# Performance work log

Measured on AMD Instinct MI355X. Metric: run time of the kernel, lower is better.

The kernel has to match this reference:

```python
"""Hybrid chunk-causal streaming encoder: one inference step for two request groups sharing weights.

Layers: even layers = retention (A) + HGRN2 (B) as parallel head groups behind one combined input
projection and one output projection; odd layers = RWKV-7 time mixing (C). Every layer is followed by a
squared-ReLU MLP. Pre-RMSNorm with adaLN shift/scale/gate from a per-sequence conditioning vector.

Inputs:
  x_prompt (BATCH, SEQ, D_MODEL), x_sample (DEC_BATCH, DEC_SEQ, D_MODEL)
  state_ret   (N_AB_LAYERS, DEC_BATCH, RET_HEADS, RET_DK, RET_DV)   retention matrix state
  state_hgrn  (N_AB_LAYERS, DEC_BATCH, HG_HEADS, HG_DK, HG_DV)      HGRN2 expanded state
  state_wkv   (N_C_LAYERS, DEC_BATCH, RW_HEADS, RW_N, RW_N)         RWKV-7 state (value x key)
  state_shift (N_C_LAYERS, DEC_BATCH, D_MODEL)                      RWKV-7 token-shift row
  c_prompt (BATCH, D_MODEL), c_sample (DEC_BATCH, D_MODEL), then weights.
Output tuple:
  (y_prompt (BATCH,SEQ,D), y_sample (DEC_BATCH,DEC_SEQ,D),
   ret_prompt (N_AB,BATCH,..), ret_sample (N_AB,DEC_BATCH,..),
   hgrn_prompt, hgrn_sample, wkv_prompt, wkv_sample, shift_prompt, shift_sample)
"""
import jax, jax.numpy as jnp
from jax import lax
import numpy as np

D_MODEL = 1024
BATCH = 1
SEQ = 16384
DEPTH = 4
DEC_BATCH = 32
DEC_SEQ = 32
PAST_LEN = 2048

CHUNK = 64
D_FF = 4 * D_MODEL
N_AB_LAYERS = (DEPTH + 1) // 2
N_C_LAYERS = DEPTH // 2
RET_HEADS = 4
RET_DK = D_MODEL // 16
RET_DV = D_MODEL // 8
ROPE_BASE = 10000.0
HG_HEADS = 4
HG_DK = D_MODEL // 8
HG_DV = D_MODEL // 8
AB_IN = 2 * RET_HEADS * RET_DK + 2 * RET_HEADS * RET_DV + 2 * HG_HEADS * HG_DK + 2 * HG_HEADS * HG_DV
AB_OUT = RET_HEADS * RET_DV + HG_HEADS * HG_DV
RW_N = 64
RW_HEADS = D_MODEL // RW_N
RW_DECAY_LORA = 64
RW_AAA_LORA = 64
RW_MV_LORA = 32
RW_GATE_LORA = 160
NORM_EPS = 1e-6
RW_LN_EPS = 64e-5


def _rmsnorm(x, g):
    xf = x.astype(jnp.float32)
    y = xf * lax.rsqrt(jnp.mean(xf * xf, -1, keepdims=True) + NORM_EPS)
    return (y * g.astype(jnp.float32)).astype(x.dtype)


def _head_rms(o):
    return o * lax.rsqrt(jnp.mean(o * o, -1, keepdims=True) + NORM_EPS)


def _rotary(x, pos):
    half = x.shape[-1] // 2
    inv = ROPE_BASE ** (-jnp.arange(half, dtype=jnp.float32) / half)
    ang = pos[:, None] * inv[None, :]
    cos = jnp.cos(ang)[None, :, None, :]
    sin = jnp.sin(ang)[None, :, None, :]
    x1, x2 = x[..., :half], x[..., half:]
    return jnp.concatenate([x1 * cos - x2 * sin, x1 * sin + x2 * cos], -1)


def _chunked_scan(step, s0, *seqs):
    b, t = seqs[0].shape[:2]
    l = min(t, CHUNK)
    n = t // l
    blocks = tuple(jnp.moveaxis(a.reshape((b, n, l) + a.shape[2:]), 1, 0) for a in seqs)
    s, out = lax.scan(lambda s, xs: step(s, *xs), s0, blocks)
    out = jnp.moveaxis(out, 0, 1)
    return out.reshape((b, t) + out.shape[3:]), s


def _retention_step(s, q, k, v):
    l = q.shape[1]
    log_g = jnp.log1p(-jnp.exp2(-5.0 - jnp.arange(RET_HEADS, dtype=jnp.float32)))
    idx = jnp.arange(l, dtype=jnp.float32)
    rel = idx[:, None] - idx[None, :]
    dmat = jnp.exp(jnp.where(rel[None] >= 0, rel[None] * log_g[:, None, None], -jnp.inf))
    scores = jnp.einsum('bihd,bjhd->bhij', q, k) * dmat
    inner = jnp.einsum('bhij,bjhe->bihe', scores, v)
    cross = jnp.einsum('bihd,bhde->bihe', q, s) * jnp.exp((idx[:, None] + 1.0) * log_g[None, :])[None, :, :, None]
    k_dec = k * jnp.exp((l - 1.0 - idx)[:, None] * log_g[None, :])[None, :, :, None]
    s_new = jnp.exp(l * log_g)[None, :, None, None] * s + jnp.einsum('bjhd,bjhe->bhde', k_dec, v)
    return s_new, inner + cross


def _hgrn2_step(s, q, k, v, log_f):
    l = q.shape[1]
    b = jnp.cumsum(log_f, axis=1)
    causal = jnp.tril(jnp.ones((l, l), dtype=bool))
    diff = b[:, :, None] - b[:, None, :]
    decay = jnp.exp(jnp.where(causal[None, :, :, None, None], diff, -jnp.inf))
    attn = jnp.einsum('bihc,bjhc,bijhc->bhij', q, k, decay)
    inner = jnp.einsum('bhij,bjhe->bihe', attn, v)
    cross = jnp.einsum('bihc,bhce->bihe', q * jnp.exp(b), s)
    b_last = b[:, -1:]
    s_new = jnp.exp(b_last[:, 0])[..., None] * s + jnp.einsum('bjhc,bjhe->bhce', k * jnp.exp(b_last - b), v)
    return s_new, inner + cross


def _mix_ab(h, pos, s_ret, s_hg, w_in, lb, hg_g, w_out):
    f32 = jnp.float32
    bsz, t, _ = h.shape
    z = (h @ w_in).astype(f32)
    widths = [RET_HEADS * RET_DK] * 2 + [RET_HEADS * RET_DV] * 2 + [HG_HEADS * HG_DK] * 2 + [HG_HEADS * HG_DV] * 2
    cuts = [int(c) for c in np.cumsum(widths)[:-1]]
    q_a, k_a, v_a, g_a, q_b, f_b, i_b, g_b = jnp.split(z, cuts, axis=-1)
    q = _rotary(q_a.reshape(bsz, t, RET_HEADS, RET_DK), pos) * (RET_DK ** -0.5)
    k = _rotary(k_a.reshape(bsz, t, RET_HEADS, RET_DK), pos)
    v = v_a.reshape(bsz, t, RET_HEADS, RET_DV)
    o_a, s_ret = _chunked_scan(_retention_step, s_ret.astype(f32), q, k, v)
    o_a = _head_rms(o_a).reshape(bsz, t, -1) * jax.nn.silu(g_a)
    lb = lb.reshape(HG_HEADS, HG_DK)
    zf = f_b.reshape(bsz, t, HG_HEADS, HG_DK)
    log_f = jnp.logaddexp(jnp.log(lb), jnp.log1p(-lb) + jax.nn.log_sigmoid(zf))
    k_b = (1.0 - lb) * jax.nn.sigmoid(-zf)
    q_h = jax.nn.silu(q_b).reshape(bsz, t, HG_HEADS, HG_DK)
    v_h = i_b.reshape(bsz, t, HG_HEADS, HG_DV)
    o_b, s_hg = _chunked_scan(_hgrn2_step, s_hg.astype(f32), q_h, k_b, v_h, log_f)
    o_b = (_head_rms(o_b) * hg_g.astype(f32)).reshape(bsz, t, -1) * jax.nn.sigmoid(g_b)
    out = jnp.concatenate([o_a, o_b], -1).astype(h.dtype) @ w_out
    return out, s_ret, s_hg


def _mix_rwkv(h, shift, s_wkv, v_first, vres, mu, w_rkv, w0, w1, w2, a0, a1, a2, g1, g2, k_k, k_a, r_k, ln_g, ln_b, w_out):
    f32 = jnp.float32
    bsz, t, d = h.shape
    prev = jnp.concatenate([shift[:, None].astype(h.dtype), h[:, :-1]], axis=1)
    xx = prev - h
    xr, xw, xk, xv, xa, xg = [h + xx * mu[i] for i in range(6)]
    r = (xr @ w_rkv[0]).astype(f32)
    k = (xk @ w_rkv[1]).astype(f32)
    v = (xv @ w_rkv[2]).astype(f32)
    if vres is None:
        v_first = v
    else:
        v0, v1, v2 = vres
        v = v + (v_first - v) * jax.nn.sigmoid((v0 + (xv @ v1) @ v2).astype(f32))
    w = -jax.nn.softplus(-(w0 + jnp.tanh(xw @ w1) @ w2).astype(f32)) - 0.5
    decay = jnp.exp(-jnp.exp(w))
    a = jax.nn.sigmoid((a0 + (xa @ a1) @ a2).astype(f32))
    g = jax.nn.sigmoid(xg @ g1) @ g2
    heads = lambda u: u.reshape(bsz, t, RW_HEADS, RW_N)
    kk = heads(k * k_k)
    kk = kk / jnp.maximum(jnp.sqrt(jnp.sum(kk * kk, -1, keepdims=True)), 1e-12)
    k_h = heads(k * (1.0 + (a - 1.0) * k_a))
    r_h, v_h, w_h, a_h = heads(r), heads(v), heads(decay), heads(a)

    def step(s, inp):
        r_t, w_t, k_t, v_t, kk_t, a_t = inp
        sa = jnp.einsum('bhij,bhj->bhi', s, -kk_t)
        s = s * w_t[:, :, None, :] + sa[..., None] * (kk_t * a_t)[:, :, None, :] + v_t[..., None] * k_t[:, :, None, :]
        return s, jnp.einsum('bhij,bhj->bhi', s, r_t)

    tm = lambda u: jnp.moveaxis(u, 1, 0)
    s_wkv, y = lax.scan(step, s_wkv.astype(f32), tuple(tm(u) for u in (r_h, w_h, k_h, v_h, kk, a_h)))
    y = tm(y)
    mean = jnp.mean(y, -1, keepdims=True)
    var = jnp.mean(jnp.square(y - mean), -1, keepdims=True)
    y = ((y - mean) * lax.rsqrt(var + RW_LN_EPS)).reshape(bsz, t, d) * ln_g + ln_b
    y = y + (jnp.sum(r_h * k_h * r_k, -1, keepdims=True) * v_h).reshape(bsz, t, d)
    out = (y * g).astype(h.dtype) @ w_out
    return out, s_wkv, h[:, -1], v_first


def _trunk(x, c, pos, s_ret, s_hg, s_wkv, s_shift, W):
    lb_all = jnp.cumsum(jax.nn.softmax(W['hg_lb'].astype(jnp.float32), axis=0), axis=0)
    lb_all = lb_all - lb_all[:1]
    cond = jax.nn.silu(c)
    new_ret, new_hg, new_wkv, new_shift = [], [], [], []
    v_first = None
    for layer in range(DEPTH):
        mod = cond @ W['mod_w'][layer] + W['mod_b'][layer]
        sh1, sc1, gt1, sh2, sc2, gt2 = [u[:, None] for u in jnp.split(mod, 6, axis=-1)]
        hmix = _rmsnorm(x, W['norm_mix_g'][layer]) * (1.0 + sc1) + sh1
        m = layer // 2
        if layer % 2 == 0:
            out, r_s, h_s = _mix_ab(hmix, pos, s_ret[m], s_hg[m], W['ab_w_in'][m], lb_all[m], W['hg_norm_g'][m], W['ab_w_out'][m])
            new_ret.append(r_s)
            new_hg.append(h_s)
        else:
            vres = None if m == 0 else (W['rw_v0'][m - 1], W['rw_v1'][m - 1], W['rw_v2'][m - 1])
            out, w_s, sh_s, v_first = _mix_rwkv(hmix, s_shift[m], s_wkv[m], v_first, vres, W['rw_mu'][m], W['rw_w_rkv'][m], W['rw_w0'][m], W['rw_w1'][m], W['rw_w2'][m], W['rw_a0'][m], W['rw_a1'][m], W['rw_a2'][m], W['rw_g1'][m], W['rw_g2'][m], W['rw_k_k'][m], W['rw_k_a'][m], W['rw_r_k'][m], W['rw_ln_g'][m], W['rw_ln_b'][m], W['rw_w_out'][m])
            new_wkv.append(w_s)
            new_shift.append(sh_s)
        x = x + gt1 * out
        hmlp = _rmsnorm(x, W['norm_mlp_g'][layer]) * (1.0 + sc2) + sh2
        x = x + gt2 * (jnp.square(jax.nn.relu(hmlp @ W['mlp_w1'][layer])) @ W['mlp_w2'][layer])
    y = _rmsnorm(x, W['final_g'])
    return (y, jnp.stack(new_ret).astype(s_ret.dtype), jnp.stack(new_hg).astype(s_hg.dtype),
            jnp.stack(new_wkv).astype(s_wkv.dtype), jnp.stack(new_shift).astype(s_shift.dtype))


def setup_inputs(seed: int = 0) -> dict:
    key = jax.random.key(seed)
    ks = iter(jax.random.split(key, 64))
    f32 = jnp.float32

    def nrm(shape, scale):
        return scale * jax.random.normal(next(ks), shape, f32)

    def uni(shape, lo, hi):
        return jax.random.uniform(next(ks), shape, f32, lo, hi)

    d = D_MODEL
    return {
        'x_prompt': nrm((BATCH, SEQ, d), 1.0),
        'x_sample': nrm((DEC_BATCH, DEC_SEQ, d), 1.0),
        'state_ret': nrm((N_AB_LAYERS, DEC_BATCH, RET_HEADS, RET_DK, RET_DV), 0.5),
        'state_hgrn': nrm((N_AB_LAYERS, DEC_BATCH, HG_HEADS, HG_DK, HG_DV), 0.5),
        'state_wkv': nrm((N_C_LAYERS, DEC_BATCH, RW_HEADS, RW_N, RW_N), 0.3),
        'state_shift': nrm((N_C_LAYERS, DEC_BATCH, d), 1.0),
        'c_prompt': nrm((BATCH, d), 1.0),
        'c_sample': nrm((DEC_BATCH, d), 1.0),
        'mod_w': nrm((DEPTH, d, 6 * d), 0.5 * d ** -0.5),
        'mod_b': nrm((DEPTH, 6 * d), 0.02),
        'norm_mix_g': 1.0 + nrm((DEPTH, d), 0.05),
        'norm_mlp_g': 1.0 + nrm((DEPTH, d), 0.05),
        'final_g': 1.0 + nrm((d,), 0.05),
        'mlp_w1': nrm((DEPTH, d, D_FF), d ** -0.5),
        'mlp_w2': nrm((DEPTH, D_FF, d), D_FF ** -0.5),
        'ab_w_in': nrm((N_AB_LAYERS, d, AB_IN), d ** -0.5),
        'ab_w_out': nrm((N_AB_LAYERS, AB_OUT, d), AB_OUT ** -0.5),
        'hg_lb': nrm((N_AB_LAYERS, HG_HEADS * HG_DK), 1.0),
        'hg_norm_g': 1.0 + nrm((N_AB_LAYERS, HG_DV), 0.05),
        'rw_mu': uni((N_C_LAYERS, 6, d), 0.0, 1.0),
        'rw_w_rkv': nrm((N_C_LAYERS, 3, d, d), d ** -0.5),
        'rw_w0': uni((N_C_LAYERS, d), -4.0, 0.5),
        'rw_w1': nrm((N_C_LAYERS, d, RW_DECAY_LORA), d ** -0.5),
        'rw_w2': nrm((N_C_LAYERS, RW_DECAY_LORA, d), 0.1 * RW_DECAY_LORA ** -0.5),
        'rw_a0': nrm((N_C_LAYERS, d), 0.5),
        'rw_a1': nrm((N_C_LAYERS, d, RW_AAA_LORA), d ** -0.5),
        'rw_a2': nrm((N_C_LAYERS, RW_AAA_LORA, d), 0.1 * RW_AAA_LORA ** -0.5),
        'rw_v0': 1.0 + nrm((N_C_LAYERS - 1, d), 0.1),
        'rw_v1': nrm((N_C_LAYERS - 1, d, RW_MV_LORA), d ** -0.5),
        'rw_v2': nrm((N_C_LAYERS - 1, RW_MV_LORA, d), 0.1 * RW_MV_LORA ** -0.5),
        'rw_g1': nrm((N_C_LAYERS, d, RW_GATE_LORA), d ** -0.5),
        'rw_g2': nrm((N_C_LAYERS, RW_GATE_LORA, d), RW_GATE_LORA ** -0.5),
        'rw_k_k': 0.85 + nrm((N_C_LAYERS, d), 0.05),
        'rw_k_a': 1.0 + nrm((N_C_LAYERS, d), 0.05),
        'rw_r_k': nrm((N_C_LAYERS, RW_HEADS, RW_N), 0.1),
        'rw_ln_g': 1.0 + nrm((N_C_LAYERS, d), 0.05),
        'rw_ln_b': nrm((N_C_LAYERS, d), 0.02),
        'rw_w_out': nrm((N_C_LAYERS, d, d), d ** -0.5),
    }


def reference(x_prompt, x_sample, state_ret, state_hgrn, state_wkv, state_shift, c_prompt, c_sample,
              mod_w, mod_b, norm_mix_g, norm_mlp_g, final_g, mlp_w1, mlp_w2, ab_w_in, ab_w_out, hg_lb, hg_norm_g,
              rw_mu, rw_w_rkv, rw_w0, rw_w1, rw_w2, rw_a0, rw_a1, rw_a2, rw_v0, rw_v1, rw_v2, rw_g1, rw_g2,
              rw_k_k, rw_k_a, rw_r_k, rw_ln_g, rw_ln_b, rw_w_out):
    W = dict(mod_w=mod_w, mod_b=mod_b, norm_mix_g=norm_mix_g, norm_mlp_g=norm_mlp_g, final_g=final_g,
             mlp_w1=mlp_w1, mlp_w2=mlp_w2, ab_w_in=ab_w_in, ab_w_out=ab_w_out, hg_lb=hg_lb, hg_norm_g=hg_norm_g,
             rw_mu=rw_mu, rw_w_rkv=rw_w_rkv, rw_w0=rw_w0, rw_w1=rw_w1, rw_w2=rw_w2, rw_a0=rw_a0, rw_a1=rw_a1,
             rw_a2=rw_a2, rw_v0=rw_v0, rw_v1=rw_v1, rw_v2=rw_v2, rw_g1=rw_g1, rw_g2=rw_g2, rw_k_k=rw_k_k,
             rw_k_a=rw_k_a, rw_r_k=rw_r_k, rw_ln_g=rw_ln_g, rw_ln_b=rw_ln_b, rw_w_out=rw_w_out)
    f32 = jnp.float32
    bp = x_prompt.shape[0]
    dt = x_prompt.dtype
    pos_p = jnp.arange(x_prompt.shape[1], dtype=f32)
    pos_s = PAST_LEN + jnp.arange(x_sample.shape[1], dtype=f32)
    z_ret = jnp.zeros((N_AB_LAYERS, bp, RET_HEADS, RET_DK, RET_DV), dt)
    z_hg = jnp.zeros((N_AB_LAYERS, bp, HG_HEADS, HG_DK, HG_DV), dt)
    z_wkv = jnp.zeros((N_C_LAYERS, bp, RW_HEADS, RW_N, RW_N), dt)
    z_sh = jnp.zeros((N_C_LAYERS, bp, D_MODEL), dt)
    y_p, ret_p, hg_p, wkv_p, sh_p = _trunk(x_prompt, c_prompt, pos_p, z_ret, z_hg, z_wkv, z_sh, W)
    y_s, ret_s, hg_s, wkv_s, sh_s = _trunk(x_sample, c_sample, pos_s, state_ret, state_hgrn, state_wkv, state_shift, W)
    return (y_p, y_s, ret_p, ret_s, hg_p, hg_s, wkv_p, wkv_s, sh_p, sh_s)
```

## Files before the change

### kernel.hip

```cpp
#include <hip/hip_runtime.h>
#include <cstdio>
#include <cstdint>

#define LAS __attribute__((address_space(3)))
#define GAS __attribute__((address_space(1)))
typedef unsigned short bf16_t;
typedef short bf16x8 __attribute__((ext_vector_type(8)));
typedef float f32x4 __attribute__((ext_vector_type(4)));
typedef float f32x2 __attribute__((ext_vector_type(2)));
typedef unsigned u32x4 __attribute__((ext_vector_type(4)));
typedef unsigned u32x2 __attribute__((ext_vector_type(2)));

#ifndef LOCAL_SKIP
#define LOCAL_SKIP 0
#endif
constexpr int D = 1024, MP = 16384, MS = 1024, M = MP + MS, NSEQ = 33, DFF = 4096, ABIN = 3584;
constexpr int NCHUNK = 288;
constexpr int SLOT_E = 4 * 8192 + 4 * 16384;
constexpr float NORM_EPS = 1e-6f, RW_LN_EPS = 64e-5f;

constexpr size_t MiB = 1u << 20;
constexpr size_t WS_CTL = 0, WS_MOD = 1 * MiB, ZERO_BYTES = 65536;
constexpr size_t WS_ROPE = 5 * MiB;
constexpr size_t WS_ARENA = 10 * MiB;
constexpr size_t AR_W1 = 0, AR_W2 = 8 * MiB, AR_WIN = 16 * MiB, AR_WOUT = 23 * MiB, AR_WC1 = 16 * MiB, AR_WC2 = 32 * MiB, AR_WO = 34 * MiB;
constexpr size_t WS_VFIRST = 46 * MiB;
constexpr size_t WS_XN0 = 80 * MiB, WS_XN = WS_XN0 + 2048;
constexpr size_t WS_PREVS = 115 * MiB;
constexpr size_t WS_R1 = 118 * MiB;
constexpr size_t WS_Z = WS_R1, WS_STATE = WS_R1 + 120 * MiB, WS_DEC = WS_R1 + 174 * MiB;
constexpr size_t WS_H = WS_R1;
constexpr size_t WS_RKV = WS_R1, WS_LO = WS_R1 + 102 * MiB, WS_WLOG = WS_R1 + 136 * MiB, WS_G = WS_R1 + 170 * MiB;
constexpr size_t WS_TST = WS_R1 + 102 * MiB;
constexpr size_t WS_REC = WS_R1 + 204 * MiB, WS_BON = WS_R1 + 269 * MiB;
constexpr int REC_B = 16640;
constexpr size_t WS_END = WS_R1 + 271 * MiB;

__device__ const double ROPE_REV[32] = {0.15915494309189535, 0.11934937021124886, 0.089499401608891013, 0.067115083005227255, 0.050329212104487035, 0.037741584717419771, 0.028302195830623399, 0.02122365276477766, 0.015915494309189534, 0.011934937021124886, 0.0089499401608891024, 0.0067115083005227253, 0.0050329212104487037, 0.0037741584717419772, 0.0028302195830623399, 0.0021223652764777662, 0.0015915494309189536, 0.0011934937021124885, 0.00089499401608891024, 0.0006711508300522726, 0.00050329212104487033, 0.00037741584717419774, 0.00028302195830623395, 0.00021223652764777661, 0.00015915494309189535, 0.00011934937021124886, 8.9499401608891018e-05, 6.7115083005227254e-05, 5.0329212104487035e-05, 3.7741584717419777e-05, 2.8302195830623396e-05, 2.1223652764777659e-05};

__device__ __forceinline__ unsigned f2bf(float f) { unsigned u = __builtin_bit_cast(unsigned, f); return (u + 0x7fffu + ((u >> 16) & 1u)) >> 16; }
typedef __bf16 bf16x2_t __attribute__((ext_vector_type(2)));
__device__ __forceinline__ unsigned pk2(float lo, float hi) { const f32x2 v = {lo, hi}; const bf16x2_t b = __builtin_convertvector(v, bf16x2_t); return __builtin_bit_cast(unsigned, b); }
__device__ __forceinline__ float bf2f(unsigned short b) { return __builtin_bit_cast(float, (unsigned)b << 16); }
__device__ __forceinline__ float bflo(unsigned w) { return __builtin_bit_cast(float, w << 16); }
__device__ __forceinline__ float bfhi(unsigned w) { return __builtin_bit_cast(float, w & 0xffff0000u); }
__device__ __forceinline__ float sigmoidf_(float x) { return 1.f / (1.f + __expf(-x)); }
__device__ __forceinline__ float siluf_(float x) { return x / (1.f + __expf(-x)); }
__device__ __forceinline__ float wave_sum(float v) {
#pragma unroll
    for (int o = 1; o < 64; o <<= 1) v += __shfl_xor(v, o);
    return v;
}
__device__ __forceinline__ int otid() { int t = threadIdx.x; asm volatile("" : "+v"(t)); return t; }
__device__ __forceinline__ int seq_of_row(int r) { return r < MP ? 0 : 1 + ((r - MP) >> 5); }
#define LDS_WAIT() asm volatile("s_waitcnt lgkmcnt(0)" ::: "memory")
#define VM_WAIT() asm volatile("s_waitcnt vmcnt(0)" ::: "memory")

namespace pg8 {
constexpr int BM = 256, BK = 64, HALF = 128, HTB = HALF * BK * 2, STAGE_BYTES = 8 * HTB, NXCD = 8, WGM = 8;
__host__ __device__ __forceinline__ int lds_byte(int r, int c) { const int st = (r >> 4) * 2 + (c >> 5), rr = r & 15, cc = c & 31, ob = rr * 64 + cc * 2; return st * 1024 + (ob ^ (((ob >> 9) & 1) << 5)); }
__host__ __device__ __forceinline__ void stage_rc(int b, int& R, int& C) { const int st = b / 1024, sb = b % 1024, swz = sb ^ (((sb >> 9) & 1) << 5); R = (st >> 1) * 16 + swz / 64; C = (st & 1) * 32 + (swz % 64) / 2; }
__host__ __device__ __forceinline__ int perm32(int rho) { const int n = rho >> 4, i = rho & 15; return 8 * (i >> 2) + 4 * n + (i & 3); }

struct Unit { int pm, pn; };
template <int LDA_, int LDB_, int K_, int GSHIFT_, int GSTRIDE_, int KSPLIT_, int DELTAP_> struct Geo {
    static constexpr int LDA = LDA_, LDB = LDB_, K = K_, GSHIFT = GSHIFT_, GSTRIDE = GSTRIDE_, KSPLIT = KSPLIT_, DELTAP = DELTAP_;
};
template <class GC> struct Gemm {
    const bf16_t* A; const bf16_t* Bt; const bf16_t* A2s;
    __device__ __forceinline__ const char* a_base(const Unit& u) const { return (const char*)(A + (size_t)u.pm * BM * GC::LDA + (size_t)(u.pn >> GC::GSHIFT) * GC::GSTRIDE); }
    __device__ __forceinline__ long a_delta(const Unit& u) const {
        if constexpr (GC::KSPLIT >= GC::K / BK) return 0;
        else { if (u.pm < 64) return (long)GC::DELTAP;
            return (long)((const char*)(A2s + (size_t)(u.pm - 64) * BM * GC::LDA) - a_base(u)) - (long)GC::KSPLIT * BK * 2; }
    }
};
struct StaticOrder {
    int nM, nN, nwg, G, c;
    __host__ __device__ void init(int M_, int N_, int G_, int c_) { nM = M_ / BM; nN = N_ / BM; nwg = nM * nN; G = G_; c = c_; }
    __host__ __device__ bool next(int i, Unit& u) const {
        const long L = (long)i * G + c; if (L >= nwg) return false;
        int wgid = (int)L; { const int q = nwg / NXCD, r = nwg % NXCD, xcd = wgid % NXCD, off = wgid / NXCD; wgid = (xcd < r ? xcd * (q + 1) : r * (q + 1) + (xcd - r) * q) + off; }
        const int nig = WGM * nN, gid = wgid / nig, fm = gid * WGM, gsz = (nM - fm) < WGM ? (nM - fm) : WGM;
        u.pm = fm + ((wgid % nig) % gsz); u.pn = (wgid % nig) / gsz; return true;
    }
};
__device__ __forceinline__ unsigned cvt_pk_bf16(float lo, float hi) { return pk2(lo, hi); }

template <class Epi, class Sched, class GC, bool ALIGN_EPI = false, bool SP2 = false>
__device__ __forceinline__ void gemm_phase(LAS unsigned char* lds, const Gemm<GC> g, const Sched& S, const Epi& E) {
    const int tid = otid(), wid = __builtin_amdgcn_readfirstlane(tid >> 6), lane = tid & 63, wr = wid >> 2, wc = wid & 3, fr = lane & 15, fq = lane >> 4;
    constexpr int K = GC::K, nt = K / BK, ksplit = GC::KSPLIT;
    unsigned voffA[2], voffB[2];
#pragma unroll
    for (int i = 0; i < 2; ++i) { int R, C; stage_rc(tid * 16 + i * 8192, R, C); const int Rb = Epi::PERM ? ((R & ~31) + perm32(R & 31)) : R;
        voffA[i] = (unsigned)(R * GC::LDA + C) * 2u; voffB[i] = (unsigned)(Rb * GC::LDB + C) * 2u; }
    constexpr size_t kstep = (size_t)(BK * 2);
    constexpr size_t hstepA = (size_t)HALF * GC::LDA * 2, hstepB = (size_t)HALF * GC::LDB * 2;
    constexpr size_t tstepB = 2 * hstepB;
    const unsigned ldsw = (unsigned)wid * 1024u;
    const int aoff = lds_byte(wr * 64 + fr, fq * 8), boff = lds_byte(wc * 32 + fr, fq * 8);
#define PG8_SA(b, h) (((b) * 2 + (h)) * HTB)
#define PG8_SB(b, h) ((4 + (b) * 2 + (h)) * HTB)
#define PG8_STAGE(bufoff, gbase, voff) do { _Pragma("unroll") for (int _i = 0; _i < 2; ++_i) \
        __builtin_amdgcn_global_load_lds((const unsigned*)((const char*)(gbase) + (voff)[_i]), (LAS unsigned*)(lds + (bufoff) + ldsw + _i * 8192), 16, 0, 0); } while (0)
#define PG8_LDA(dst, b, h) do { _Pragma("unroll") for (int m = 0; m < 4; ++m) _Pragma("unroll") for (int k = 0; k < 2; ++k) dst[m][k] = *(const LAS bf16x8*)(lds + PG8_SA(b, h) + aoff + m * 2048 + k * 1024); } while (0)
#define PG8_LDB(dst, b, h) do { _Pragma("unroll") for (int n = 0; n < 2; ++n) _Pragma("unroll") for (int k = 0; k < 2; ++k) dst[n][k] = *(const LAS bf16x8*)(lds + PG8_SB(b, h) + boff + n * 2048 + k * 1024); } while (0)
#define PG8_MMA(ai, bj, At, Bt) do { __builtin_amdgcn_s_setprio(1); _Pragma("unroll") for (int m = 0; m < 4; ++m) _Pragma("unroll") for (int n = 0; n < 2; ++n) _Pragma("unroll") for (int k = 0; k < 2; ++k) \
        acc[ai][bj][m][n] = __builtin_amdgcn_mfma_f32_16x16x32_bf16(Bt[n][k], At[m][k], acc[ai][bj][m][n], 0, 0, 0); __builtin_amdgcn_s_setprio(0); } while (0)
#define PG8_WAIT_V(n) asm volatile("s_waitcnt vmcnt(" #n ")" ::: "memory")
#define PG8_WAIT_L(n) asm volatile("s_waitcnt lgkmcnt(" #n ")" ::: "memory")
#define PG8_BAR __builtin_amdgcn_s_barrier()
#define PG8_SCHED __builtin_amdgcn_sched_barrier(0)
    Unit cur, nxt; int ui = 0;
    if (!S.next(0, cur)) return;
    f32x4 acc[2][2][4][2];
#pragma unroll
    for (int a = 0; a < 2; ++a)
#pragma unroll
        for (int b = 0; b < 2; ++b)
#pragma unroll
            for (int m = 0; m < 4; ++m)
#pragma unroll
                for (int n = 0; n < 2; ++n) acc[a][b][m][n] = (f32x4){0.f, 0.f, 0.f, 0.f};
    bf16x8 At[4][2], B0[2][2], B1[2][2];
    const char* cA = g.a_base(cur); const char* cB = (const char*)g.Bt + (size_t)cur.pn * tstepB; long cD = g.a_delta(cur);
    if constexpr (SP2) {
        PG8_STAGE(PG8_SB(0, 0), cB, voffB); PG8_STAGE(PG8_SB(0, 1), cB + hstepB, voffB); PG8_STAGE(PG8_SA(0, 0), cA, voffA); PG8_STAGE(PG8_SA(0, 1), cA + hstepA, voffA);
        if (wr == 1) PG8_BAR;
        PG8_WAIT_V(2); PG8_BAR;
        PG8_STAGE(PG8_SB(1, 0), cB + kstep, voffB); PG8_STAGE(PG8_SA(1, 0), cA + kstep, voffA); PG8_STAGE(PG8_SB(1, 1), cB + hstepB + kstep, voffB);
        PG8_WAIT_V(6); PG8_BAR;
    } else {
        PG8_STAGE(PG8_SB(0, 0), cB, voffB); PG8_STAGE(PG8_SA(0, 0), cA, voffA); PG8_STAGE(PG8_SB(0, 1), cB + hstepB, voffB); PG8_STAGE(PG8_SA(0, 1), cA + hstepA, voffA);
        if (wr == 1) PG8_BAR;
        PG8_WAIT_V(4); PG8_BAR;
        PG8_STAGE(PG8_SB(1, 0), cB + kstep, voffB); PG8_STAGE(PG8_SA(1, 0), cA + kstep, voffA); PG8_STAGE(PG8_SB(1, 1), cB + hstepB + kstep, voffB);
        PG8_WAIT_V(6); PG8_BAR;
    }
    for (;;) {
        const bool has_next = S.next(ui + 1, nxt);
        const char* nA = has_next ? g.a_base(nxt) : cA; const char* nB = has_next ? (const char*)g.Bt + (size_t)nxt.pn * tstepB : cB;
        const long nD = has_next ? g.a_delta(nxt) : cD;
#pragma unroll 1
        for (int t = 0; t < nt; t += 2) {
            const bool last = (t == nt - 2);
            const char* a1 = cA + (size_t)(t + 1) * kstep + (t >= ksplit ? cD : 0);
            const char* a2 = last ? nA : cA + (size_t)(t + 2) * kstep + (t + 2 >= ksplit ? cD : 0); const char* b2 = last ? nB : cB + (size_t)(t + 2) * kstep;
            const char* a3 = a2 + kstep; const char* b3 = b2 + kstep;
            if constexpr (SP2) {
            PG8_LDB(B0, 0, 0); PG8_LDB(B1, 0, 1); PG8_SCHED; PG8_LDA(At, 0, 0); PG8_STAGE(PG8_SA(1, 1), a1 + hstepA, voffA);
            PG8_WAIT_V(8); PG8_WAIT_L(0); PG8_BAR; PG8_MMA(0, 0, At, B0); PG8_MMA(0, 1, At, B1); PG8_BAR; PG8_SCHED;
            PG8_LDA(At, 0, 1); PG8_STAGE(PG8_SB(0, 0), b2, voffB); PG8_STAGE(PG8_SB(0, 1), b2 + hstepB, voffB); PG8_STAGE(PG8_SA(0, 0), a2, voffA);
            PG8_WAIT_V(8); PG8_WAIT_L(0); PG8_BAR; PG8_MMA(1, 0, At, B0); PG8_MMA(1, 1, At, B1); PG8_BAR; PG8_SCHED;
            PG8_LDB(B0, 1, 0); PG8_LDB(B1, 1, 1); PG8_SCHED; PG8_LDA(At, 1, 0); PG8_STAGE(PG8_SA(0, 1), a2 + hstepA, voffA);
            PG8_WAIT_V(8); PG8_WAIT_L(0); PG8_BAR; PG8_MMA(0, 0, At, B0); PG8_MMA(0, 1, At, B1); PG8_BAR; PG8_SCHED;
            PG8_LDA(At, 1, 1); PG8_STAGE(PG8_SB(1, 0), b3, voffB); PG8_STAGE(PG8_SB(1, 1), b3 + hstepB, voffB); PG8_STAGE(PG8_SA(1, 0), a3, voffA);
            PG8_WAIT_V(8); PG8_WAIT_L(0); PG8_BAR; PG8_MMA(1, 0, At, B0); PG8_MMA(1, 1, At, B1); PG8_BAR; PG8_SCHED;
            } else {
            PG8_LDB(B0, 0, 0); PG8_SCHED; PG8_LDA(At, 0, 0); PG8_STAGE(PG8_SA(1, 1), a1 + hstepA, voffA);
            PG8_WAIT_L(8); PG8_BAR; PG8_WAIT_L(0); PG8_MMA(0, 0, At, B0); PG8_BAR; PG8_SCHED;
            PG8_LDB(B1, 0, 1); PG8_STAGE(PG8_SB(0, 0), b2, voffB);
            PG8_BAR; PG8_WAIT_L(0); PG8_MMA(0, 1, At, B1); PG8_BAR;
            PG8_LDA(At, 0, 1); PG8_STAGE(PG8_SA(0, 0), a2, voffA);
            PG8_BAR; PG8_WAIT_L(0); PG8_MMA(1, 0, At, B0); PG8_BAR; PG8_SCHED;
            PG8_STAGE(PG8_SB(0, 1), b2 + hstepB, voffB);
            PG8_WAIT_V(6); PG8_BAR; PG8_MMA(1, 1, At, B1); PG8_BAR;
            PG8_LDB(B0, 1, 0); PG8_SCHED; PG8_LDA(At, 1, 0); PG8_STAGE(PG8_SA(0, 1), a2 + hstepA, voffA);
            PG8_WAIT_L(8); PG8_BAR; PG8_WAIT_L(0); PG8_MMA(0, 0, At, B0); PG8_BAR; PG8_SCHED;
            PG8_LDB(B1, 1, 1); PG8_STAGE(PG8_SB(1, 0), b3, voffB);
            PG8_BAR; PG8_WAIT_L(0); PG8_MMA(0, 1, At, B1); PG8_BAR;
            PG8_LDA(At, 1, 1); PG8_STAGE(PG8_SA(1, 0), a3, voffA);
            PG8_BAR; PG8_WAIT_L(0); PG8_MMA(1, 0, At, B0); PG8_BAR; PG8_SCHED;
            PG8_STAGE(PG8_SB(1, 1), b3 + hstepB, voffB);
            PG8_WAIT_V(6); PG8_BAR; PG8_MMA(1, 1, At, B1); PG8_BAR;
            }
        }
        if constexpr (ALIGN_EPI) { if (wr == 0) PG8_BAR; }
        E(acc, cur, wr, wc, fr, fq);
        if (!has_next) break;
#pragma unroll
        for (int a = 0; a < 2; ++a)
#pragma unroll
            for (int b = 0; b < 2; ++b)
#pragma unroll
                for (int m = 0; m < 4; ++m)
#pragma unroll
                    for (int n = 0; n < 2; ++n) acc[a][b][m][n] = (f32x4){0.f, 0.f, 0.f, 0.f};
        cur = nxt; cA = nA; cB = nB; cD = nD; ++ui;
        if constexpr (ALIGN_EPI) { if (wr == 1) PG8_BAR; }
    }
    PG8_WAIT_V(0);
    if constexpr (!ALIGN_EPI) { if (wr == 0) PG8_BAR; }
    PG8_BAR;
#undef PG8_SA
#undef PG8_SB
#undef PG8_STAGE
#undef PG8_LDA
#undef PG8_LDB
#undef PG8_MMA
#undef PG8_WAIT_V
#undef PG8_WAIT_L
#undef PG8_BAR
#undef PG8_SCHED
}

__device__ __forceinline__ float act_apply(float v, int act) {
    if (act == 1) { const float r = v > 0.f ? v : 0.f; return r * r; }
    if (act == 2) { const float e = __expf(-2.f * fabsf(v)); const float t = (1.f - e) / (1.f + e); return v < 0.f ? -t : t; }
    if (act == 3) return 1.f / (1.f + __expf(-v));
    return v;
}
template <int ACT> __device__ __forceinline__ void store_tile_bf16(const f32x4 (&acc)[2][2][4][2], bf16_t* base, int ldc, int row0, int col0, bf16_t* base2, int ldc2, int col2) {
#pragma unroll
    for (int ai = 0; ai < 2; ++ai)
#pragma unroll
        for (int m = 0; m < 4; ++m) { const size_t r = (size_t)(row0 + ai * HALF + m * 16);
#pragma unroll
            for (int bj = 0; bj < 2; ++bj) { f32x4 v0 = acc[ai][bj][m][0], v1 = acc[ai][bj][m][1];
#pragma unroll
                for (int q = 0; q < 4; ++q) { v0[q] = act_apply(v0[q], ACT); v1[q] = act_apply(v1[q], ACT); }
                u32x4 w; w.x = cvt_pk_bf16(v0[0], v0[1]); w.y = cvt_pk_bf16(v0[2], v0[3]); w.z = cvt_pk_bf16(v1[0], v1[1]); w.w = cvt_pk_bf16(v1[2], v1[3]);
                *(u32x4*)(base + r * ldc + col0 + bj * HALF) = w;
                if (base2) *(u32x4*)(base2 + r * ldc2 + col2 + bj * HALF) = w; } }
}
template <int ACT> struct EpiBf16 {
    static constexpr bool PERM = true;
    bf16_t* O; int ldc;
    __device__ __forceinline__ void operator()(const f32x4 (&acc)[2][2][4][2], const Unit& u, int wr, int wc, int fr, int fq) const {
        store_tile_bf16<ACT>(acc, O, ldc, u.pm * BM + wr * 64 + fr, u.pn * BM + wc * 32 + 8 * fq, nullptr, 0, 0);
    }
};
struct EpiRkv {
    static constexpr bool PERM = true;
    bf16_t* RKV; bf16_t* LO; bf16_t* vf;
    __device__ __forceinline__ void operator()(const f32x4 (&acc)[2][2][4][2], const Unit& u, int wr, int wc, int fr, int fq) const {
        const int row0 = u.pm * BM + wr * 64 + fr, cin = wc * 32 + 8 * fq;
        if (u.pn < 12) { bf16_t* b2 = (u.pn >= 8) ? vf : nullptr; store_tile_bf16<0>(acc, RKV, 3072, row0, u.pn * BM + cin, b2, 1024, (u.pn - 8) * BM + cin); }
        else if (u.pn == 12) store_tile_bf16<2>(acc, LO, 1024, row0, cin, nullptr, 0, 0);
        else if (u.pn == 15) store_tile_bf16<3>(acc, LO, 1024, row0, 768 + cin, nullptr, 0, 0);
        else store_tile_bf16<0>(acc, LO, 1024, row0, (u.pn - 12) * BM + cin, nullptr, 0, 0);
    }
};
struct EpiRes {
    static constexpr bool PERM = false;
    float* X; const float* modl; int goff;
    __device__ __forceinline__ void operator()(const f32x4 (&acc)[2][2][4][2], const Unit& u, int wr, int wc, int fr, int fq) const {
        const int col0 = u.pn * BM + wc * 32 + 4 * fq;
#pragma unroll
        for (int ai = 0; ai < 2; ++ai)
#pragma unroll
            for (int m = 0; m < 4; ++m) { const int r = u.pm * BM + ai * HALF + wr * 64 + m * 16 + fr; const float* gp = modl + (size_t)seq_of_row(r) * 6144 + goff + col0; float* xp = X + (size_t)r * D + col0;
#pragma unroll
                for (int bj = 0; bj < 2; ++bj)
#pragma unroll
                    for (int n = 0; n < 2; ++n) { const f32x4 gv = *(const f32x4*)(gp + bj * HALF + n * 16); f32x4 xv = *(f32x4*)(xp + bj * HALF + n * 16);
                        xv = xv + gv * acc[ai][bj][m][n]; *(f32x4*)(xp + bj * HALF + n * 16) = xv; }
                asm volatile("" ::: "memory"); }
    }
};
struct EpiLora2 {
    static constexpr bool PERM = false;
    bf16_t* WLOG; bf16_t* Aout; bf16_t* G; bf16_t* RKV; const bf16_t* vf; const float* w0; const float* a0; const float* v0;
    template <int GRP> __device__ __forceinline__ void run(const f32x4 (&acc)[2][2][4][2], const Unit& u, int wr, int wc, int fr, int fq) const {
        const int col0 = (u.pn & 3) * BM + wc * 32 + 4 * fq;
#pragma unroll
        for (int ai = 0; ai < 2; ++ai)
#pragma unroll
            for (int m = 0; m < 4; ++m) { const size_t r = (size_t)(u.pm * BM + ai * HALF + wr * 64 + m * 16 + fr);
#pragma unroll
                for (int bj = 0; bj < 2; ++bj)
#pragma unroll
                    for (int n = 0; n < 2; ++n) { const int c = col0 + bj * HALF + n * 16; const f32x4 a = acc[ai][bj][m][n]; f32x4 o;
                        if constexpr (GRP == 0) { const f32x4 b = *(const f32x4*)(w0 + c);
#pragma unroll
                            for (int q = 0; q < 4; ++q) { const float x = -(b[q] + a[q]); const float sp = fmaxf(x, 0.f) + __logf(1.f + __expf(-fabsf(x))); o[q] = -__expf(-sp - 0.5f); }
                            u32x2 w; w.x = cvt_pk_bf16(o[0], o[1]); w.y = cvt_pk_bf16(o[2], o[3]); *(u32x2*)(WLOG + r * D + c) = w; }
                        else if constexpr (GRP == 1) { const f32x4 b = *(const f32x4*)(a0 + c);
#pragma unroll
                            for (int q = 0; q < 4; ++q) o[q] = 1.f / (1.f + __expf(-(b[q] + a[q])));
                            u32x2 w; w.x = cvt_pk_bf16(o[0], o[1]); w.y = cvt_pk_bf16(o[2], o[3]); *(u32x2*)(Aout + r * D + c) = w; }
                        else if constexpr (GRP == 2) { const f32x4 b = *(const f32x4*)(v0 + c); const u32x2 vv = *(const u32x2*)(RKV + r * 3072 + 2048 + c), ff = *(const u32x2*)(vf + r * D + c);
                            f32x4 v4, f4; v4[0] = bflo(vv.x); v4[1] = bfhi(vv.x); v4[2] = bflo(vv.y); v4[3] = bfhi(vv.y); f4[0] = bflo(ff.x); f4[1] = bfhi(ff.x); f4[2] = bflo(ff.y); f4[3] = bfhi(ff.y);
#pragma unroll
                            for (int q = 0; q < 4; ++q) { const float gte = 1.f / (1.f + __expf(-(b[q] + a[q]))); o[q] = v4[q] + (f4[q] - v4[q]) * gte; }
                            u32x2 w; w.x = cvt_pk_bf16(o[0], o[1]); w.y = cvt_pk_bf16(o[2], o[3]); *(u32x2*)(RKV + r * 3072 + 2048 + c) = w; }
                        else { u32x2 w; w.x = cvt_pk_bf16(a[0], a[1]); w.y = cvt_pk_bf16(a[2], a[3]); *(u32x2*)(G + r * D + c) = w; } }
                asm volatile("" ::: "memory"); }
    }
    __device__ __forceinline__ void operator()(const f32x4 (&acc)[2][2][4][2], const Unit& u, int wr, int wc, int fr, int fq) const {
        const int grp = u.pn >> 2;
        if (grp == 0) run<0>(acc, u, wr, wc, fr, fq);
        else if (grp == 1) run<1>(acc, u, wr, wc, fr, fq);
        else if (grp == 2) { if (vf != nullptr) run<2>(acc, u, wr, wc, fr, fq); }
        else run<3>(acc, u, wr, wc, fr, fq);
    }
};
template <bool PERM_> struct EpiNull {
    static constexpr bool PERM = PERM_;
    __device__ __forceinline__ void operator()(const f32x4 (&acc)[2][2][4][2], const Unit&, int, int, int, int) const {
#pragma unroll
        for (int a = 0; a < 2; ++a)
#pragma unroll
            for (int b = 0; b < 2; ++b)
#pragma unroll
                for (int m = 0; m < 4; ++m)
#pragma unroll
                    for (int n = 0; n < 2; ++n) asm volatile("" :: "v"(acc[a][b][m][n]));
    }
};
}

#define RLX_AGENT __ATOMIC_RELAXED, __HIP_MEMORY_SCOPE_AGENT
#define XB_TMO      128
#define XB_XCNT(j)  (256  + 64 * (j))
#define XB_XSUB(j)  (1280 + 64 * (j))
#define XB_XGEN(j)  (2304 + 64 * (j))
#define XB_TOP      3328
#define XB_TOPGEN   3392
#define XCD_BAR_WORDS 3456
#define XB_SPIN_CAP (1u << 24)
__device__ __forceinline__ unsigned xb_ld(unsigned* p)              { return __hip_atomic_load(p, __ATOMIC_RELAXED, __HIP_MEMORY_SCOPE_AGENT); }
__device__ __forceinline__ unsigned xb_add(unsigned* p, unsigned v) { return __hip_atomic_fetch_add(p, v, __ATOMIC_RELAXED, __HIP_MEMORY_SCOPE_AGENT); }
__device__ __forceinline__ unsigned xb_xcc_id() { return (unsigned)__builtin_amdgcn_s_getreg((3 << 11) | 20) & 0xFu; }
#define XB_SPIN(cond, bar) do { unsigned _sp = 0; while (cond) { __builtin_amdgcn_s_sleep(4); \
    if ((++_sp & 255u) == 0u) { if (xb_ld(&(bar)[XB_TMO])) break; if (_sp > XB_SPIN_CAP) { atomicAdd(&(bar)[XB_TMO], 1u); break; } } } } while (0)
struct XcdBarrier { unsigned* bar; unsigned x; volatile LAS unsigned* st; };
__device__ __forceinline__ XcdBarrier xcd_barrier_post(unsigned* bar, volatile LAS unsigned* st) {
    XcdBarrier b; b.bar = bar; b.x = xb_xcc_id(); b.st = st;
    if (threadIdx.x == 0) (void)xb_add(&bar[XB_XCNT(b.x)], 1u);
    return b;
}
__device__ __forceinline__ void xcd_barrier_complete(unsigned* bar, unsigned x, unsigned& nloc, unsigned& nx) {
    const unsigned G = gridDim.x * gridDim.y * gridDim.z;
    unsigned sum, cnt, mine, sp = 0u;
    for (;;) {
        sum = 0u; cnt = 0u; mine = 0u;
#pragma unroll
        for (unsigned j = 0; j < 16; ++j) { const unsigned c = xb_ld(&bar[XB_XCNT(j)]); sum += c; cnt += (c > 0u) ? 1u : 0u; mine = (j == x) ? c : mine; }
        if (sum == G) break;
        __builtin_amdgcn_s_sleep(1);
        if ((++sp & 255u) == 0u) { if (xb_ld(&bar[XB_TMO])) break; if (sp > XB_SPIN_CAP) { atomicAdd(&bar[XB_TMO], 1u); break; } }
    }
    nloc = mine > 0u ? mine : 1u; nx = cnt > 0u ? cnt : 1u;
}
__device__ __forceinline__ void xcd_barrier(const XcdBarrier& b) {
    asm volatile("s_waitcnt vmcnt(0)" ::: "memory");
    __syncthreads();
    if (threadIdx.x == 0) {
        unsigned* bar = b.bar;
        __builtin_amdgcn_s_waitcnt(0);
        unsigned nloc = b.st[0], nx = b.st[1];
        if (nloc == 0u) { xcd_barrier_complete(bar, b.x, nloc, nx); b.st[0] = nloc; b.st[1] = nx; }
        const unsigned old = xb_add(&bar[XB_XSUB(b.x)], 1u);
        const unsigned gen = old / nloc;
        if (old + 1u == (gen + 1u) * nloc) {
            __builtin_amdgcn_fence(__ATOMIC_RELEASE, "agent");
            asm volatile("s_waitcnt vmcnt(0)" ::: "memory");
            const unsigned og = xb_add(&bar[XB_TOP], 1u);
            const unsigned tg = og / nx;
            if (og + 1u == (tg + 1u) * nx) xb_add(&bar[XB_TOPGEN], 1u);
            else XB_SPIN(xb_ld(&bar[XB_TOPGEN]) == tg, bar);
            __builtin_amdgcn_fence(__ATOMIC_ACQUIRE, "agent");
            xb_add(&bar[XB_XGEN(b.x)], 1u);
            asm volatile("s_waitcnt vmcnt(0)" ::: "memory");
        } else {
            XB_SPIN(xb_ld(&bar[XB_XGEN(b.x)]) == gen, bar);
            __builtin_amdgcn_fence(__ATOMIC_ACQUIRE, "agent");
            asm volatile("s_waitcnt vmcnt(0)" ::: "memory");
        }
    }
    __syncthreads();
}

constexpr int NWAVES = 8, NT = NWAVES * 64;
constexpr int RING_BYTES = 131072, LDSCTL_OFF = RING_BYTES, MISC_OFF = LDSCTL_OFF + 320, LDS_BYTES = 147456;
constexpr int CW_BAR = 4096;

struct Args { const float* in[38]; float* out; unsigned char* ws; };
struct Frame {
    LAS unsigned char* lds; volatile LAS unsigned* MISC;
    int wave, vcu, G;
    const float* const* in; float* out; unsigned char* ws;
};
enum { I_XP = 0, I_XS, I_SRET, I_SHG, I_SWKV, I_SSHIFT, I_CP, I_CS, I_MODW, I_MODB, I_NMIXG, I_NMLPG, I_FINALG, I_W1, I_W2, I_ABWIN, I_ABWOUT, I_HGLB, I_HGNG,
       I_MU, I_WRKV, I_RW0, I_RW1, I_RW2, I_RA0, I_RA1, I_RA2, I_RV0, I_RV1, I_RV2, I_RG1, I_RG2, I_RKK, I_RKA, I_RRK, I_RLNG, I_RLNB, I_RWOUT };
constexpr size_t O_Y = 0, O_RETP = 17825792, O_RETS = 17891328, O_HGP = 19988480, O_HGS = 20119552, O_WKVP = 24313856, O_WKVS = 24444928, O_SHP = 28639232, O_SHS = 28641280;

__device__ __forceinline__ void transpose_item(const float* W, int N, bf16_t* WT, int ldt, int row_off, int col_off, const float* mu, int mode, LAS float* scr, int item, int lane) {
    const int nblk = N / 32, kb = item / nblk, nb = item % nblk, k0 = 64 * kb, n0 = 32 * nb;
#pragma unroll 8
    for (int i = 0; i < 32; ++i) { const int kk = 2 * i + (lane >> 5); float s = 1.f; if (mode == 1) s = 1.f - mu[k0 + kk]; else if (mode == 2) s = mu[k0 + kk];
        scr[kk * 33 + (lane & 31)] = W[(size_t)(k0 + kk) * N + n0 + (lane & 31)] * s; }
    LDS_WAIT(); asm volatile("" ::: "memory");
    const int c = lane & 7;
#pragma unroll
    for (int j = 0; j < 4; ++j) { const int n = (lane >> 3) + 8 * j; const LAS float* s = scr + (8 * c) * 33 + n;
        u32x4 o; o.x = pk2(s[0 * 33], s[1 * 33]); o.y = pk2(s[2 * 33], s[3 * 33]); o.z = pk2(s[4 * 33], s[5 * 33]); o.w = pk2(s[6 * 33], s[7 * 33]);
        *(u32x4*)(WT + (size_t)(row_off + n0 + n) * ldt + col_off + k0 + 8 * c) = o; }
    LDS_WAIT(); asm volatile("" ::: "memory");
}
__device__ __forceinline__ void convert_layer_weights(Frame& F, int layer) {
    const int tid = otid(); const int lane = tid & 63; (void)lane;
    LAS float* scr = (LAS float*)(F.lds + F.wave * 16384);
    const int gw = F.vcu * NWAVES + F.wave, NGW = F.G * NWAVES;
    unsigned char* ar = F.ws + WS_ARENA;
    const int m = layer >> 1;
    constexpr int I_1 = (D / 64) * (DFF / 32), I_2 = (DFF / 64) * (D / 32);
    const float* w1 = F.in[I_W1] + (size_t)layer * D * DFF; const float* w2 = F.in[I_W2] + (size_t)layer * DFF * D;
    if ((layer & 1) == 0) {
        constexpr int I_IN = (D / 64) * (ABIN / 32), I_OUT = (D / 64) * (D / 32), NI = I_1 + I_2 + I_IN + I_OUT;
        const float* win = F.in[I_ABWIN] + (size_t)m * D * ABIN; const float* wout = F.in[I_ABWOUT] + (size_t)m * D * D;
        for (int it = gw; it < NI; it += NGW) { int r = it;
            if (r < I_1) { transpose_item(w1, DFF, (bf16_t*)(ar + AR_W1), D, 0, 0, nullptr, 0, scr, r, lane); continue; } r -= I_1;
            if (r < I_2) { transpose_item(w2, D, (bf16_t*)(ar + AR_W2), DFF, 0, 0, nullptr, 0, scr, r, lane); continue; } r -= I_2;
            if (r < I_IN) { transpose_item(win, ABIN, (bf16_t*)(ar + AR_WIN), D, 0, 0, nullptr, 0, scr, r, lane); continue; } r -= I_IN;
            transpose_item(wout, D, (bf16_t*)(ar + AR_WOUT), D, 0, 0, nullptr, 0, scr, r, lane); }
    } else {
        constexpr int I_P = (D / 64) * (D / 32), NI = I_1 + I_2 + 7 * I_P;
        const float* mu = F.in[I_MU] + (size_t)m * 6 * D; const float* wrkv = F.in[I_WRKV] + (size_t)m * 3 * D * D; const float* wo = F.in[I_RWOUT] + (size_t)m * D * D;
        bf16_t* wc1 = (bf16_t*)(ar + AR_WC1);
        for (int it = gw; it < NI; it += NGW) { int r = it;
            if (r < I_1) { transpose_item(w1, DFF, (bf16_t*)(ar + AR_W1), D, 0, 0, nullptr, 0, scr, r, lane); continue; } r -= I_1;
            if (r < I_2) { transpose_item(w2, D, (bf16_t*)(ar + AR_W2), DFF, 0, 0, nullptr, 0, scr, r, lane); continue; } r -= I_2;
            if (r < 6 * I_P) { const int p = r / (2 * I_P), hf = (r / I_P) & 1, mi = (p == 0) ? 0 : (p == 1 ? 2 : 3);
                transpose_item(wrkv + (size_t)p * D * D, D, wc1, 2048, p * D, hf * D, mu + mi * D, 1 + hf, scr, r % I_P, lane); continue; } r -= 6 * I_P;
            transpose_item(wo, D, (bf16_t*)(ar + AR_WO), D, 0, 0, nullptr, 0, scr, r, lane); }
        const int gt = F.vcu * NT + tid, NG = F.G * NT;
        const float* lw1 = F.in[I_RW1] + (size_t)m * D * 64; const float* la1 = F.in[I_RA1] + (size_t)m * D * 64; const float* lv1 = F.in[I_RV1]; const float* lg1 = F.in[I_RG1] + (size_t)m * D * 160;
        for (int idx = gt; idx < 1024 * 2048; idx += NG) { const int n = idx >> 11, k = idx & 2047, kk = k & 1023, s = n >> 8, nn = n & 255;
            const float* src = (s == 0) ? lw1 : (s == 1) ? la1 : (s == 2) ? lv1 : lg1; const int ns = (s == 0 || s == 1) ? 64 : (s == 2 ? 32 : 160); const int mi = (s == 0) ? 1 : (s == 1) ? 4 : (s == 2) ? 3 : 5;
            float v = 0.f; if (nn < ns && !(s == 2 && m == 0)) { const float muv = mu[mi * D + kk]; v = src[(size_t)kk * ns + nn] * (k < 1024 ? 1.f - muv : muv); }
            wc1[(size_t)(3072 + n) * 2048 + k] = (bf16_t)f2bf(v); }
        bf16_t* wc2 = (bf16_t*)(ar + AR_WC2);
        const float* lw2 = F.in[I_RW2] + (size_t)m * 64 * D; const float* la2 = F.in[I_RA2] + (size_t)m * 64 * D; const float* lv2 = F.in[I_RV2]; const float* lg2 = F.in[I_RG2] + (size_t)m * 160 * D;
        for (int idx = gt; idx < 4096 * 256; idx += NG) { const int k = idx >> 12, n = idx & 4095, g = n >> 10, nn = n & 1023;
            const float* src = (g == 0) ? lw2 : (g == 1) ? la2 : (g == 2) ? lv2 : lg2; const int ks = (g == 0 || g == 1) ? 64 : (g == 2 ? 32 : 160);
            float v = 0.f; if (k < ks && !(g == 2 && m == 0)) v = src[(size_t)k * D + nn];
            wc2[(size_t)n * 256 + k] = (bf16_t)f2bf(v); }
    }
}

__device__ __forceinline__ void mod_phase(Frame& F) {
    const int tid = otid(); const int lane = tid & 63;
    const float* __restrict__ SC = (const float*)(F.ws + WS_MOD + 3584 * 1024);
    float* MOD = (float*)(F.ws + WS_MOD);
    LAS float* red = (LAS float*)F.lds;
    for (int task = F.vcu; task < 4 * 96; task += F.G) { const int l = task / 96, n = (task % 96) * 64 + lane, ks = F.wave;
        const float* w = F.in[I_MODW] + ((size_t)l * D + ks * 128) * 6144 + n;
        float acc[NSEQ];
#pragma unroll
        for (int s = 0; s < NSEQ; ++s) acc[s] = 0.f;
        for (int k = 0; k < 128; k += 4) { const float w0 = w[(size_t)k * 6144], w1 = w[(size_t)(k + 1) * 6144], w2 = w[(size_t)(k + 2) * 6144], w3 = w[(size_t)(k + 3) * 6144];
#pragma unroll
            for (int s = 0; s < NSEQ; ++s) { const f32x4 c4 = *(const f32x4*)(SC + s * D + ks * 128 + k); acc[s] += (c4[0] * w0 + c4[1] * w1) + (c4[2] * w2 + c4[3] * w3); } }
        __syncthreads();
#pragma unroll
        for (int s = 0; s < NSEQ; ++s) red[(F.wave * NSEQ + s) * 64 + lane] = acc[s];
        __syncthreads();
        for (int i = tid; i < NSEQ * 64; i += NT) { const int s = i >> 6, c = i & 63; float t = F.in[I_MODB][l * 6144 + (task % 96) * 64 + c];
#pragma unroll
            for (int q = 0; q < 8; ++q) t += red[(q * NSEQ + s) * 64 + c];
            MOD[((size_t)l * NSEQ + s) * 6144 + (task % 96) * 64 + c] = t; }
    }
    __syncthreads();
}

__device__ __forceinline__ void prologue(Frame& F) {
    const int tid = otid(); const int lane = tid & 63; (void)lane;
    const int gt = F.vcu * NT + tid, NG = F.G * NT;
    { const f32x4* xp = (const f32x4*)F.in[I_XP]; const f32x4* xs = (const f32x4*)F.in[I_XS]; f32x4* o = (f32x4*)F.out;
      for (int i = gt; i < M * (D / 4); i += NG) o[i] = (i < MP * (D / 4)) ? xp[i] : xs[i - MP * (D / 4)]; }
    { f32x2* tab = (f32x2*)(F.ws + WS_ROPE);
      for (int i = gt; i < 16384 * 32; i += NG) { const int p = i >> 5, d = i & 31; double rev = (double)p * ROPE_REV[d]; rev -= floor(rev); const float fr = (float)rev;
          tab[i] = (f32x2){__builtin_amdgcn_cosf(fr), __builtin_amdgcn_sinf(fr)}; } }
    { unsigned* z = (unsigned*)(F.ws + WS_XN0); for (int i = gt; i < 512; i += NG) z[i] = 0u; }
    { float* SC = (float*)(F.ws + WS_MOD + 3584 * 1024);
      for (int i = gt; i < NSEQ * D; i += NG) { const int s = i >> 10, k = i & 1023; const float c = (s == 0) ? F.in[I_CP][k] : F.in[I_CS][(size_t)(s - 1) * D + k]; SC[i] = siluf_(c); } }
    convert_layer_weights(F, 0);
}

template <int MODE> __device__ __forceinline__ void norm_pass(Frame& F, int layer) {
    const int tid = otid(); const int lane = tid & 63; (void)lane;
    const int gw = F.vcu * NWAVES + F.wave, NGW = F.G * NWAVES; const int m = layer >> 1;
    const float* MOD = (const float*)(F.ws + WS_MOD) + (size_t)layer * NSEQ * 6144;
    const float* gvec = (MODE == 3) ? F.in[I_FINALG] : (MODE == 2 ? F.in[I_NMLPG] + layer * D : F.in[I_NMIXG] + layer * D);
    const int shoff = (MODE == 2) ? 3072 : 0, scoff = (MODE == 2) ? 4096 : 1024;
    bf16_t* XN = (bf16_t*)(F.ws + WS_XN); bf16_t* PREVS = (bf16_t*)(F.ws + WS_PREVS);
    for (int r = gw; r < M; r += NGW) {
        float* xrow = F.out + (size_t)r * D; const f32x4* xr = (const f32x4*)xrow + lane;
        f32x4 v[4]; float s2 = 0.f;
#pragma unroll
        for (int j = 0; j < 4; ++j) { v[j] = xr[64 * j]; s2 += (v[j].x * v[j].x + v[j].y * v[j].y) + (v[j].z * v[j].z + v[j].w * v[j].w); }
        const float rstd = 1.f / sqrtf(wave_sum(s2) * (1.f / D) + NORM_EPS);
        const int seq = seq_of_row(r); const float* mp = MOD + (size_t)seq * 6144;
#pragma unroll
        for (int j = 0; j < 4; ++j) { const int c = 4 * lane + 256 * j; const f32x4 g4 = *(const f32x4*)(gvec + c); f32x4 o = v[j] * rstd * g4;
            if (MODE == 3) { *((f32x4*)xrow + lane + 64 * j) = o; continue; }
            const f32x4 sc = *(const f32x4*)(mp + scoff + c), sh = *(const f32x4*)(mp + shoff + c);
            o = o * (1.f + sc) + sh;
            const unsigned long long pk = (unsigned long long)pk2(o.x, o.y) | ((unsigned long long)pk2(o.z, o.w) << 32);
            *(unsigned long long*)(XN + (size_t)r * D + c) = pk;
            if (MODE == 1) {
                if (r >= MP) { const int t = (r - MP) & 31; if (t < 31) *(unsigned long long*)(PREVS + (size_t)(r - MP + 1) * D + c) = pk;
                    else *(f32x4*)(F.out + O_SHS + ((size_t)m * 32 + ((r - MP) >> 5)) * D + c) = o;
                    if (t == 0) { const f32x4 ss = *(const f32x4*)(F.in[I_SSHIFT] + ((size_t)m * 32 + ((r - MP) >> 5)) * D + c);
                        *(unsigned long long*)(PREVS + (size_t)(r - MP) * D + c) = (unsigned long long)pk2(ss.x, ss.y) | ((unsigned long long)pk2(ss.z, ss.w) << 32); } }
                else if (r == MP - 1) *(f32x4*)(F.out + O_SHP + (size_t)m * D + c) = o;
            } }
    }
}

template <int MT, int NTT> __device__ __forceinline__ void wave_mm_nt(f32x4 (&acc)[MT][NTT], const LAS bf16_t* X, int ldx, const LAS bf16_t* Y, int ldy, int K, int fr, int fq) {
    for (int k0 = 0; k0 < K; k0 += 32) {
        bf16x8 xa[MT], yb[NTT];
#pragma unroll
        for (int i = 0; i < MT; ++i) xa[i] = *(const LAS bf16x8*)(X + (16 * i + fr) * ldx + k0 + 8 * fq);
#pragma unroll
        for (int j = 0; j < NTT; ++j) yb[j] = *(const LAS bf16x8*)(Y + (16 * j + fr) * ldy + k0 + 8 * fq);
#pragma unroll
        for (int i = 0; i < MT; ++i)
#pragma unroll
            for (int j = 0; j < NTT; ++j) acc[i][j] = __builtin_amdgcn_mfma_f32_16x16x32_bf16(yb[j], xa[i], acc[i][j], 0, 0, 0);
    }
}

constexpr int LQS = 0, LKS = 18432, LQG = 36864, LVT = 55296, LST = 73728, LPS = 108544, LRED = 117760, LBS = 118784;
__device__ __forceinline__ void chunk_geom(int c, int& r0, int& pos0) { if (c < 256) { r0 = 64 * c; pos0 = 64 * c; } else { r0 = MP + 32 * (c - 256); pos0 = 2048; } }

template <int L, bool HG, bool SUMMARY> __device__ __forceinline__ void ab_load(Frame& F, int layer, int c, int h) {
    const int tid = otid(); const int lane = tid & 63; (void)lane;
    const int m = layer >> 1; int r0, pos0; chunk_geom(c, r0, pos0);
    const bf16_t* Z = (const bf16_t*)(F.ws + WS_Z);
    LAS bf16_t* QS = (LAS bf16_t*)(F.lds + LQS); LAS bf16_t* KS = (LAS bf16_t*)(F.lds + LKS); LAS bf16_t* QG = (LAS bf16_t*)(F.lds + LQG); LAS bf16_t* VT = (LAS bf16_t*)(F.lds + LVT);
    constexpr int LDT = L + 8;
    if constexpr (HG) {
        constexpr int TQ = L / 4; LAS float* BS = (LAS float*)(F.lds + LBS);
        const int ch = tid & 127, qtr = tid >> 7;
        float lb = 0.f;
        if (m == 1) { const float a0 = F.in[I_HGLB][h * 128 + ch], a1 = F.in[I_HGLB][512 + h * 128 + ch]; lb = 1.f / (1.f + __expf(a0 - a1)); }
        { constexpr int NP = L * 16;
#pragma unroll
          for (int q = 0; q < (NP + NT - 1) / NT; ++q) { const int v = tid + q * NT; if (NP % NT == 0 || v < NP) { const int j = v >> 4, c8 = v & 15; const size_t zr = (size_t)(r0 + j) * ABIN + h * 128 + c8 * 8;
                  const u32x4 zf4 = *(const u32x4*)(Z + zr + 2048), v4 = *(const u32x4*)(Z + zr + 2560);
                  *(LAS u32x4*)(QG + j * 136 + c8 * 8) = zf4; *(LAS u32x4*)(KS + j * 136 + c8 * 8) = v4;
                  if constexpr (!SUMMARY) { const u32x4 q4 = *(const u32x4*)(Z + zr + 1536); *(LAS u32x4*)(QS + j * 136 + c8 * 8) = q4; } } } }
        __syncthreads();
        float zf[TQ], cs[TQ]; float run = 0.f;
#pragma unroll
        for (int jj = 0; jj < TQ; ++jj) { const int j = qtr * TQ + jj; zf[jj] = bf2f(QG[j * 136 + ch]);
            float lf; if (lb == 0.f) lf = fminf(zf[jj], 0.f) - __logf(1.f + __expf(-fabsf(zf[jj]))); else lf = __logf(lb + (1.f - lb) * sigmoidf_(zf[jj]));
            run += lf; cs[jj] = run; }
        BS[qtr * 128 + ch] = run;
        __syncthreads();
        const float b0 = BS[ch], b1 = BS[128 + ch], b2 = BS[256 + ch], b3 = BS[384 + ch];
        const float off = (qtr > 0 ? b0 : 0.f) + (qtr > 1 ? b1 : 0.f) + (qtr > 2 ? b2 : 0.f), bL = (b0 + b1) + (b2 + b3), bmid = b0 + b1;
        if constexpr (SUMMARY) {
#pragma unroll
            for (int jj = 0; jj < TQ; ++jj) { const int j = qtr * TQ + jj; const float b = off + cs[jj]; const float kb = (1.f - lb) * sigmoidf_(-zf[jj]);
                VT[ch * LDT + j] = KS[j * 136 + ch]; QS[ch * LDT + j] = (bf16_t)f2bf(kb * __expf(bL - b)); }
            if (qtr == 0) ((float*)(F.ws + WS_DEC))[((size_t)c * 4 + h) * 128 + ch] = __expf(bL);
        } else {
#pragma unroll
            for (int jj = 0; jj < TQ; ++jj) { const int j = qtr * TQ + jj; const float b = off + cs[jj]; const float kb = (1.f - lb) * sigmoidf_(-zf[jj]);
                const float q = siluf_(bf2f(QS[j * 136 + ch]));
                VT[ch * LDT + j] = KS[j * 136 + ch];
                QS[j * 136 + ch] = (bf16_t)f2bf(q * __expf(b - bmid)); KS[j * 136 + ch] = (bf16_t)f2bf(kb * __expf(bmid - b)); QG[j * 136 + ch] = (bf16_t)f2bf(q * __expf(b)); }
        }
    } else {
        const float logg = log1pf(-exp2f(-5.f - (float)h));
        const f32x2* rope = (const f32x2*)(F.ws + WS_ROPE);
        for (int it = tid; it < L * 4; it += NT) { const int j = it >> 2, d8 = it & 3; const size_t zr = (size_t)(r0 + j) * ABIN;
            const f32x2* rp = rope + (size_t)(pos0 + j) * 32 + d8 * 8;
            const u32x4 k1 = *(const u32x4*)(Z + zr + 256 + h * 64 + d8 * 8), k2 = *(const u32x4*)(Z + zr + 256 + h * 64 + 32 + d8 * 8);
            const float gk = __expf((float)(L - 1 - j) * logg), gq = __expf((float)(j + 1) * logg);
            u32x4 q1 = (u32x4){0, 0, 0, 0}, q2 = q1; if constexpr (!SUMMARY) { q1 = *(const u32x4*)(Z + zr + h * 64 + d8 * 8); q2 = *(const u32x4*)(Z + zr + h * 64 + 32 + d8 * 8); }
#pragma unroll
            for (int e = 0; e < 8; ++e) { const f32x2 cs_ = rp[e]; const unsigned wk1 = k1[e >> 1], wk2 = k2[e >> 1]; const float x1 = (e & 1) ? bfhi(wk1) : bflo(wk1), x2 = (e & 1) ? bfhi(wk2) : bflo(wk2);
                const float o1 = x1 * cs_.x - x2 * cs_.y, o2 = x1 * cs_.y + x2 * cs_.x; const int d = d8 * 8 + e;
                if constexpr (SUMMARY) { QS[d * LDT + j] = (bf16_t)f2bf(o1 * gk); QS[(d + 32) * LDT + j] = (bf16_t)f2bf(o2 * gk); }
                else { KS[j * 72 + d] = (bf16_t)f2bf(o1); KS[j * 72 + d + 32] = (bf16_t)f2bf(o2);
                    const unsigned wq1 = q1[e >> 1], wq2 = q2[e >> 1]; const float y1 = (e & 1) ? bfhi(wq1) : bflo(wq1), y2 = (e & 1) ? bfhi(wq2) : bflo(wq2);
                    const float p1 = (y1 * cs_.x - y2 * cs_.y) * 0.125f, p2 = (y1 * cs_.y + y2 * cs_.x) * 0.125f;
                    QS[j * 72 + d] = (bf16_t)f2bf(p1); QS[j * 72 + d + 32] = (bf16_t)f2bf(p2); QG[j * 72 + d] = (bf16_t)f2bf(p1 * gq); QG[j * 72 + d + 32] = (bf16_t)f2bf(p2 * gq); } } }
        for (int it = tid; it < L * 16; it += NT) { const int j = it >> 4, e8 = it & 15; const u32x4 vv = *(const u32x4*)(Z + (size_t)(r0 + j) * ABIN + 512 + h * 128 + e8 * 8);
#pragma unroll
            for (int e = 0; e < 8; ++e) { const unsigned w = vv[e >> 1]; VT[(e8 * 8 + e) * LDT + j] = (bf16_t)((e & 1) ? (w >> 16) : (w & 0xffffu)); } }
    }
}

template <int L, bool HG> __device__ __forceinline__ void ab_summary_unit(Frame& F, int layer, int c, int h) {
    const int tid = otid(); const int lane = tid & 63; (void)lane;
    constexpr int DK = HG ? 128 : 64, NCT = DK / 16, LDT = L + 8;
    __syncthreads();
    ab_load<L, HG, true>(F, layer, c, h);
    __syncthreads();
    const int fr = lane & 15, fq = lane >> 4;
    const LAS bf16_t* KDT = (const LAS bf16_t*)(F.lds + LQS); const LAS bf16_t* VT = (const LAS bf16_t*)(F.lds + LVT);
    f32x4 acc[1][NCT];
#pragma unroll
    for (int j = 0; j < NCT; ++j) acc[0][j] = (f32x4){0.f, 0.f, 0.f, 0.f};
    wave_mm_nt<1, NCT>(acc, VT + F.wave * 16 * LDT, LDT, KDT, LDT, L, fr, fq);
    bf16_t* ST = (bf16_t*)(F.ws + WS_STATE) + (size_t)c * SLOT_E + (HG ? 32768 + h * 16384 : h * 8192);
    const int e = F.wave * 16 + fr;
#pragma unroll
    for (int j = 0; j < NCT; ++j) { u32x2 w; w.x = pk2(acc[0][j][0], acc[0][j][1]); w.y = pk2(acc[0][j][2], acc[0][j][3]); *(u32x2*)(ST + (size_t)e * DK + 16 * j + 4 * fq) = w; }
}

template <int L, bool HG> __device__ __forceinline__ void ab_output_unit(Frame& F, int layer, int c, int h) {
    const int tid = otid(); const int lane = tid & 63; (void)lane;
    constexpr int DK = HG ? 128 : 64, LDQ = HG ? 136 : 72, LDT = L + 8, NIT = L / 16, WPI = 8 / NIT, ET = 8 / WPI, TPW = (NIT * NIT >= 8) ? NIT * NIT / 8 : 1;
    const int m = layer >> 1; int r0, pos0; chunk_geom(c, r0, pos0);
    __syncthreads();
    ab_load<L, HG, false>(F, layer, c, h);
    LAS bf16_t* QS = (LAS bf16_t*)(F.lds + LQS); LAS bf16_t* KS = (LAS bf16_t*)(F.lds + LKS); LAS bf16_t* QG = (LAS bf16_t*)(F.lds + LQG); LAS bf16_t* VT = (LAS bf16_t*)(F.lds + LVT);
    LAS bf16_t* STl = (LAS bf16_t*)(F.lds + LST); LAS bf16_t* PS = (LAS bf16_t*)(F.lds + LPS); LAS float* RED = (LAS float*)(F.lds + LRED);
    { const bf16_t* ST = (const bf16_t*)(F.ws + WS_STATE) + (size_t)c * SLOT_E + (HG ? 32768 + h * 16384 : h * 8192);
      for (int it = tid; it < 128 * DK / 8; it += NT) { const int e = it / (DK / 8), c8 = it % (DK / 8); *(LAS u32x4*)(STl + e * LDQ + c8 * 8) = *(const u32x4*)(ST + (size_t)e * DK + c8 * 8); } }
    __syncthreads();
    const int fr = lane & 15, fq = lane >> 4, w = F.wave;
    const float logg = HG ? 0.f : log1pf(-exp2f(-5.f - (float)h));
    if (w * TPW < NIT * NIT) {
        const int it = (w * TPW) / NIT, jt0 = (w * TPW) % NIT;
        f32x4 sc[1][TPW];
#pragma unroll
        for (int q = 0; q < TPW; ++q) sc[0][q] = (f32x4){0.f, 0.f, 0.f, 0.f};
        wave_mm_nt<1, TPW>(sc, QS + it * 16 * LDQ, LDQ, KS + jt0 * 16 * LDQ, LDQ, DK, fr, fq);
        const int i = it * 16 + fr;
#pragma unroll
        for (int q = 0; q < TPW; ++q) { float p[4];
#pragma unroll
            for (int r = 0; r < 4; ++r) { const int j = (jt0 + q) * 16 + 4 * fq + r; float v = sc[0][q][r]; if (!HG) v *= __expf((float)(i - j) * logg); p[r] = (j <= i) ? v : 0.f; }
            u32x2 pw; pw.x = pk2(p[0], p[1]); pw.y = pk2(p[2], p[3]); *(LAS u32x2*)(PS + i * LDT + (jt0 + q) * 16 + 4 * fq) = pw; }
    }
    __syncthreads();
    const int it = w % NIT, eg = w / NIT;
    f32x4 o[1][ET];
#pragma unroll
    for (int q = 0; q < ET; ++q) o[0][q] = (f32x4){0.f, 0.f, 0.f, 0.f};
    wave_mm_nt<1, ET>(o, PS + it * 16 * LDT, LDT, VT + eg * ET * 16 * LDT, LDT, L, fr, fq);
    wave_mm_nt<1, ET>(o, QG + it * 16 * LDQ, LDQ, STl + eg * ET * 16 * LDQ, LDQ, DK, fr, fq);
    float ss = 0.f;
#pragma unroll
    for (int q = 0; q < ET; ++q) ss += (o[0][q][0] * o[0][q][0] + o[0][q][1] * o[0][q][1]) + (o[0][q][2] * o[0][q][2] + o[0][q][3] * o[0][q][3]);
    ss += __shfl_xor(ss, 16); ss += __shfl_xor(ss, 32);
    const int i = it * 16 + fr;
    if (fq == 0) RED[i * 4 + eg] = ss;
    __syncthreads();
    float tot = 0.f;
#pragma unroll
    for (int q = 0; q < WPI; ++q) tot += RED[i * 4 + q];
    const float rstd = 1.f / sqrtf(tot * (1.f / 128.f) + NORM_EPS);
    const bf16_t* Z = (const bf16_t*)(F.ws + WS_Z); bf16_t* O = (bf16_t*)(F.ws + WS_XN);
    const size_t row = (size_t)(r0 + i);
#pragma unroll
    for (int q = 0; q < ET; ++q) { const int e = (eg * ET + q) * 16 + 4 * fq; const u32x2 gw = *(const u32x2*)(Z + row * ABIN + (HG ? 3072 : 1024) + h * 128 + e);
        const float g4[4] = {bflo(gw.x), bfhi(gw.x), bflo(gw.y), bfhi(gw.y)}; float ov[4];
#pragma unroll
        for (int r = 0; r < 4; ++r) { if (HG) ov[r] = o[0][q][r] * rstd * F.in[I_HGNG][m * 128 + e + r] * sigmoidf_(g4[r]); else ov[r] = o[0][q][r] * rstd * siluf_(g4[r]); }
        u32x2 ow; ow.x = pk2(ov[0], ov[1]); ow.y = pk2(ov[2], ov[3]); *(u32x2*)(O + row * D + (HG ? 512 : 0) + h * 128 + e) = ow; }
}

template <bool DRY = false> __device__ __forceinline__ void ab_scan(Frame& F, int layer) {
    const int tid = otid(); const int lane = tid & 63; (void)lane;
    const int m = layer >> 1;
    unsigned* ST32 = (unsigned*)(F.ws + WS_STATE); const float* DEC = (const float*)(F.ws + WS_DEC);
    constexpr int NP = SLOT_E / 2;
    const int gt = F.vcu * NT + tid;
    if (gt < NP) {
        const int eo = 2 * gt; const bool hg = eo >= 32768; const int eo2 = hg ? eo - 32768 : eo; const int head = hg ? eo2 >> 14 : eo2 >> 13; const int cch = hg ? (eo2 & 127) : (eo2 & 63); const int e = hg ? ((eo2 & 16383) >> 7) : ((eo2 & 8191) >> 6);
        const float gdec = hg ? 0.f : __expf(64.f * log1pf(-exp2f(-5.f - (float)head)));
        float s0 = 0.f, s1 = 0.f;
        for (int c0 = 0; c0 < 256; c0 += 8) {
            unsigned kv[8]; float d0[8], d1[8];
#pragma unroll
            for (int u = 0; u < 8; ++u) { kv[u] = ST32[(size_t)(c0 + u) * NP + gt]; if (hg) { const f32x2 dd = *(const f32x2*)(DEC + ((size_t)(c0 + u) * 4 + head) * 128 + cch); d0[u] = dd.x; d1[u] = dd.y; } else { d0[u] = gdec; d1[u] = gdec; } }
#pragma unroll
            for (int u = 0; u < 8; ++u) { const unsigned pw = pk2(s0, s1); if constexpr (DRY) asm volatile("" :: "v"(pw)); else ST32[(size_t)(c0 + u) * NP + gt] = pw; s0 = d0[u] * s0 + bflo(kv[u]); s1 = d1[u] * s1 + bfhi(kv[u]); }
        }
        float* outp = hg ? F.out + O_HGP + (size_t)m * 65536 + head * 16384 : F.out + O_RETP + (size_t)m * 32768 + head * 8192;
        outp[(size_t)cch * 128 + e] = s0; outp[(size_t)(cch + 1) * 128 + e] = s1;
    } else {
        const int NG2 = F.G * NT - NP; if (NG2 <= 0) return;
        for (int idx = gt - NP; idx < 32 * NP; idx += NG2) { const int b = idx / NP, pr = idx % NP;
            const int eo = 2 * pr; const bool hg = eo >= 32768; const int eo2 = hg ? eo - 32768 : eo; const int head = hg ? eo2 >> 14 : eo2 >> 13; const int cch = hg ? (eo2 & 127) : (eo2 & 63); const int e = hg ? ((eo2 & 16383) >> 7) : ((eo2 & 8191) >> 6);
            float d0, d1; if (hg) { const f32x2 dd = *(const f32x2*)(DEC + ((size_t)(256 + b) * 4 + head) * 128 + cch); d0 = dd.x; d1 = dd.y; } else { d0 = d1 = __expf(32.f * log1pf(-exp2f(-5.f - (float)head))); }
            const size_t so = hg ? ((size_t)(m * 32 + b) * 4 + head) * 16384 : ((size_t)(m * 32 + b) * 4 + head) * 8192;
            const float* sin_ = (hg ? F.in[I_SHG] : F.in[I_SRET]) + so; float* sout = F.out + (hg ? O_HGS : O_RETS) + so;
            const float i0 = sin_[(size_t)cch * 128 + e], i1 = sin_[(size_t)(cch + 1) * 128 + e];
            const unsigned kv = ST32[(size_t)(256 + b) * NP + pr]; if constexpr (!DRY) ST32[(size_t)(256 + b) * NP + pr] = pk2(i0, i1);
            sout[(size_t)cch * 128 + e] = d0 * i0 + bflo(kv); sout[(size_t)(cch + 1) * 128 + e] = d1 * i1 + bfhi(kv); }
    }
}

constexpr int RL_AT = 0, RL_RT = 9216, RL_BT = 18432, RL_KT = 27648, RL_BHT = 36864, RL_KHT = 46080, RL_VT = 55296, RL_AAB = 64512, RL_AAK = 81920, RL_ARB = 91136, RL_ARK = 100352,
              RL_U0T = 109568, RL_VEC = 118784, RL_PSUM = 119808;
constexpr int RL_G = RL_AAB, RL_WW = RL_BT, RL_APT = RL_AAK;
constexpr int RL_PL = RL_AT, RL_RL = RL_BT, RL_Y0L = RL_BT + 4608, RL_QTL = RL_AAB, RL_S = RL_BHT;
__device__ __forceinline__ int pperm(int k) { return 32 * (k >> 5) + 8 * ((k >> 2) & 3) + 4 * ((k >> 4) & 1) + (k & 3); }

template <bool DRY = false> __device__ __forceinline__ void rwkv_out_epilogue(Frame& F, int m, const f32x4 (&y)[4], size_t row, int h, int fq) {
    bf16_t* RKV = (bf16_t*)(F.ws + WS_RKV); const bf16_t* GG = (const bf16_t*)(F.ws + WS_G); const float* BON = (const float*)(F.ws + WS_BON);
    float s1 = 0.f;
#pragma unroll
    for (int nt = 0; nt < 4; ++nt) s1 += (y[nt][0] + y[nt][1]) + (y[nt][2] + y[nt][3]);
    s1 += __shfl_xor(s1, 16); s1 += __shfl_xor(s1, 32);
    const float mean = s1 * (1.f / 64.f); float s2 = 0.f;
#pragma unroll
    for (int nt = 0; nt < 4; ++nt)
#pragma unroll
        for (int r = 0; r < 4; ++r) { const float d = y[nt][r] - mean; s2 += d * d; }
    s2 += __shfl_xor(s2, 16); s2 += __shfl_xor(s2, 32);
    const float rstd = 1.f / sqrtf(s2 * (1.f / 64.f) + RW_LN_EPS), bon = BON[row * 16 + h];
#pragma unroll
    for (int nt = 0; nt < 4; ++nt) { const int i = h * 64 + 16 * nt + 4 * fq;
        const f32x4 lg = *(const f32x4*)(F.in[I_RLNG] + m * D + i), lb = *(const f32x4*)(F.in[I_RLNB] + m * D + i);
        const u32x2 vv = *(const u32x2*)(RKV + row * 3072 + 2048 + i), gg = *(const u32x2*)(GG + row * D + i);
        const float v4[4] = {bflo(vv.x), bfhi(vv.x), bflo(vv.y), bfhi(vv.y)}, g4[4] = {bflo(gg.x), bfhi(gg.x), bflo(gg.y), bfhi(gg.y)}; float o[4];
#pragma unroll
        for (int r = 0; r < 4; ++r) o[r] = ((y[nt][r] - mean) * rstd * lg[r] + lb[r] + bon * v4[r]) * g4[r];
        u32x2 w; w.x = pk2(o[0], o[1]); w.y = pk2(o[2], o[3]); if constexpr (DRY) asm volatile("" :: "v"(w.x), "v"(w.y)); else *(u32x2*)(RKV + row * 3072 + i) = w; }
}

template <int S, int L> struct SubstQ {
    static constexpr int RQ = L / 4, NV4 = RQ / 4;
    static __device__ __forceinline__ void run(float (&x)[RQ], f32x4 (&aq)[3][NV4], const LAS float* ap) {
        if constexpr (S < L - 1) {
            if constexpr (S + 2 < L - 1) {
#pragma unroll
                for (int k = 0; k < NV4; ++k) aq[(S + 2) % 3][k] = *(const LAS f32x4*)(ap + (S + 2) * 68 + 4 * k);
            }
            constexpr int own = S / RQ, ctrl = own * 0x55;
            const float xs = __builtin_bit_cast(float, __builtin_amdgcn_update_dpp(0, __builtin_bit_cast(int, x[S % RQ]), ctrl, 0xf, 0xf, false));
#pragma unroll
            for (int k = 0; k < NV4; ++k) { x[4 * k] += aq[S % 3][k][0] * xs; x[4 * k + 1] += aq[S % 3][k][1] * xs; x[4 * k + 2] += aq[S % 3][k][2] * xs; x[4 * k + 3] += aq[S % 3][k][3] * xs;
                asm volatile("" : "+v"(x[4 * k]), "+v"(x[4 * k + 1]), "+v"(x[4 * k + 2]), "+v"(x[4 * k + 3])); }
            asm volatile("" ::: "memory");
            SubstQ<S + 1, L>::run(x, aq, ap);
        }
    }
};
template <int L, bool DRY = false> __device__ __forceinline__ void rwkv_local_unit(Frame& F, int layer, int c, int h) {
    const int tid = otid(); const int lane = tid & 63, fr = lane & 15, fq = lane >> 4, w = F.wave;
    constexpr int NIT = L / 16; constexpr bool SAMPLE = (L == 32);
    const int m = layer >> 1; int r0, pos0; chunk_geom(c, r0, pos0);
    bf16_t* RKV = (bf16_t*)(F.ws + WS_RKV); const bf16_t* WLOG = (const bf16_t*)(F.ws + WS_WLOG); const bf16_t* AA = (const bf16_t*)(F.ws + WS_XN);
    LAS bf16_t* AT = (LAS bf16_t*)(F.lds + RL_AT); LAS bf16_t* RT = (LAS bf16_t*)(F.lds + RL_RT); LAS bf16_t* BT = (LAS bf16_t*)(F.lds + RL_BT); LAS bf16_t* KT = (LAS bf16_t*)(F.lds + RL_KT);
    LAS bf16_t* BHT = (LAS bf16_t*)(F.lds + RL_BHT); LAS bf16_t* KHT = (LAS bf16_t*)(F.lds + RL_KHT); LAS bf16_t* VT = (LAS bf16_t*)(F.lds + RL_VT);
    LAS float* AAB = (LAS float*)(F.lds + RL_AAB); LAS bf16_t* AAK = (LAS bf16_t*)(F.lds + RL_AAK); LAS bf16_t* ARB = (LAS bf16_t*)(F.lds + RL_ARB); LAS bf16_t* ARK = (LAS bf16_t*)(F.lds + RL_ARK);
    LAS bf16_t* U0T = (LAS bf16_t*)(F.lds + RL_U0T); LAS float* GMID = (LAS float*)(F.lds + RL_VEC); LAS float* GLV = GMID + 64; LAS float* EGM = GMID + 128; LAS float* PSUM = (LAS float*)(F.lds + RL_PSUM);
    LAS float* G = (LAS float*)(F.lds + RL_G); LAS float* WW = (LAS float*)(F.lds + RL_WW); LAS bf16_t* APT = (LAS bf16_t*)(F.lds + RL_APT);
    __syncthreads();
    const int t = tid >> 3, c8 = tid & 7; const bool act = t < L;
    float rr[8], kkv[8], bb[8], kh[8], vv[8];
    if (act) { const size_t row = (size_t)(r0 + t); const int col = h * 64 + 8 * c8;
        const u32x4 r4 = *(const u32x4*)(RKV + row * 3072 + col), k4 = *(const u32x4*)(RKV + row * 3072 + 1024 + col), v4 = *(const u32x4*)(RKV + row * 3072 + 2048 + col);
        const u32x4 w4 = *(const u32x4*)(WLOG + row * D + col), a4 = *(const u32x4*)(AA + row * D + col);
        const float* kkp = F.in[I_RKK] + m * D + col; const float* kap = F.in[I_RKA] + m * D + col; const float* rkp = F.in[I_RRK] + m * D + col;
        float ss = 0.f, bon = 0.f;
#pragma unroll
        for (int e = 0; e < 8; ++e) { const float kx = (e & 1) ? bfhi(k4[e >> 1]) : bflo(k4[e >> 1]), al = (e & 1) ? bfhi(a4[e >> 1]) : bflo(a4[e >> 1]);
            rr[e] = (e & 1) ? bfhi(r4[e >> 1]) : bflo(r4[e >> 1]); vv[e] = (e & 1) ? bfhi(v4[e >> 1]) : bflo(v4[e >> 1]);
            kkv[e] = kx * kkp[e]; ss += kkv[e] * kkv[e]; kh[e] = kx * (1.f + (al - 1.f) * kap[e]); bb[e] = al; bon += rr[e] * kh[e] * rkp[e];
            G[t * 64 + 8 * c8 + e] = (e & 1) ? bfhi(w4[e >> 1]) : bflo(w4[e >> 1]); }
        ss += __shfl_xor(ss, 1); ss += __shfl_xor(ss, 2); ss += __shfl_xor(ss, 4); bon += __shfl_xor(bon, 1); bon += __shfl_xor(bon, 2); bon += __shfl_xor(bon, 4);
        const float inv = 1.f / fmaxf(sqrtf(ss), 1e-12f);
#pragma unroll
        for (int e = 0; e < 8; ++e) { kkv[e] *= inv; bb[e] *= kkv[e]; }
        if (c8 == 0) ((float*)(F.ws + WS_BON))[row * 16 + h] = bon; }
    __syncthreads();
    { constexpr int TE = L / 8; const int j = tid & 63, e8 = tid >> 6; float cs[TE]; float run = 0.f;
#pragma unroll
      for (int q = 0; q < TE; ++q) { run += G[(e8 * TE + q) * 64 + j]; cs[q] = run; }
      PSUM[e8 * 64 + j] = run;
      __syncthreads();
      float off = 0.f, gm = 0.f, gl = 0.f;
#pragma unroll
      for (int q = 0; q < 8; ++q) { const float p = PSUM[q * 64 + j]; if (q < e8) off += p; if (q < 4) gm += p; gl += p; }
#pragma unroll
      for (int q = 0; q < TE; ++q) G[(e8 * TE + q) * 64 + j] = off + cs[q];
      if (e8 == 0) { GMID[j] = gm; GLV[j] = gl; EGM[j] = __expf(gm); if (!SAMPLE) ((float*)(F.ws + WS_REC + ((size_t)c * 16 + h) * REC_B + 16384))[j] = __expf(gl); } }
    __syncthreads();
    if (act) { float fa[8], fr_[8], fb[8], fk[8];
#pragma unroll
        for (int e = 0; e < 8; ++e) { const int j = 8 * c8 + e; const float g = G[t * 64 + j], gp = (t > 0) ? G[(t - 1) * 64 + j] : 0.f, gm = GMID[j], gl = GLV[j];
            const float ed = __expf(gm - g), eu = __expf(g - gm), el = __expf(gl - g);
            fa[e] = -kkv[e] * __expf(gp - gm); fr_[e] = rr[e] * eu; fb[e] = bb[e] * ed; fk[e] = kh[e] * ed;
            if constexpr (!(DRY && (LOCAL_SKIP & 4))) { BHT[j * 72 + t] = (bf16_t)f2bf(bb[e] * el); KHT[j * 72 + t] = (bf16_t)f2bf(kh[e] * el); VT[j * 72 + t] = (bf16_t)f2bf(vv[e]); } }
        u32x4 p;
        p.x = pk2(fa[0], fa[1]); p.y = pk2(fa[2], fa[3]); p.z = pk2(fa[4], fa[5]); p.w = pk2(fa[6], fa[7]); *(LAS u32x4*)(AT + t * 72 + 8 * c8) = p;
        p.x = pk2(fr_[0], fr_[1]); p.y = pk2(fr_[2], fr_[3]); p.z = pk2(fr_[4], fr_[5]); p.w = pk2(fr_[6], fr_[7]); *(LAS u32x4*)(RT + t * 72 + 8 * c8) = p;
        p.x = pk2(fb[0], fb[1]); p.y = pk2(fb[2], fb[3]); p.z = pk2(fb[4], fb[5]); p.w = pk2(fb[6], fb[7]); *(LAS u32x4*)(BT + t * 72 + 8 * c8) = p;
        p.x = pk2(fk[0], fk[1]); p.y = pk2(fk[2], fk[3]); p.z = pk2(fk[4], fk[5]); p.w = pk2(fk[6], fk[7]); *(LAS u32x4*)(KT + t * 72 + 8 * c8) = p; }
    __syncthreads();
    if constexpr (DRY && (LOCAL_SKIP & 2)) return;
    { constexpr int TPW = (NIT * NIT >= 8) ? NIT * NIT / 8 : 1;
      if (w * TPW < NIT * NIT) { const int it = (w * TPW) / NIT, jt0 = (w * TPW) % NIT;
          f32x4 ab[1][TPW], ak[1][TPW], rb[1][TPW], rk[1][TPW];
#pragma unroll
          for (int q = 0; q < TPW; ++q) { ab[0][q] = (f32x4){0.f, 0.f, 0.f, 0.f}; ak[0][q] = ab[0][q]; rb[0][q] = ab[0][q]; rk[0][q] = ab[0][q]; }
          wave_mm_nt<1, TPW>(ab, AT + it * 16 * 72, 72, BT + jt0 * 16 * 72, 72, 64, fr, fq); wave_mm_nt<1, TPW>(ak, AT + it * 16 * 72, 72, KT + jt0 * 16 * 72, 72, 64, fr, fq);
          wave_mm_nt<1, TPW>(rb, RT + it * 16 * 72, 72, BT + jt0 * 16 * 72, 72, 64, fr, fq); wave_mm_nt<1, TPW>(rk, RT + it * 16 * 72, 72, KT + jt0 * 16 * 72, 72, 64, fr, fq);
          const int tt = it * 16 + fr;
#pragma unroll
          for (int q = 0; q < TPW; ++q) { const int s0 = (jt0 + q) * 16 + 4 * fq; f32x4 fab; float fak[4], frb[4], frk[4];
#pragma unroll
              for (int r = 0; r < 4; ++r) { const int sx = s0 + r; fab[r] = (sx < tt) ? ab[0][q][r] : 0.f; fak[r] = (sx < tt) ? ak[0][q][r] : 0.f; frb[r] = (sx <= tt) ? rb[0][q][r] : 0.f; frk[r] = (sx <= tt) ? rk[0][q][r] : 0.f; }
#pragma unroll
              for (int r = 0; r < 4; ++r) AAB[(s0 + r) * 68 + tt] = fab[r];
              u32x2 p; p.x = pk2(fak[0], fak[1]); p.y = pk2(fak[2], fak[3]); *(LAS u32x2*)(AAK + tt * 72 + s0) = p;
              p.x = pk2(frb[0], frb[1]); p.y = pk2(frb[2], frb[3]); *(LAS u32x2*)(ARB + tt * 72 + s0) = p;
              p.x = pk2(frk[0], frk[1]); p.y = pk2(frk[2], frk[3]); *(LAS u32x2*)(ARK + tt * 72 + s0) = p; } } }
    __syncthreads();
    { constexpr int TP3 = NIT / 2; const int it = (w * TP3) / 4, nt0 = (w * TP3) % 4;
      f32x4 ww[1][TP3];
#pragma unroll
      for (int q = 0; q < TP3; ++q) ww[0][q] = (f32x4){0.f, 0.f, 0.f, 0.f};
      wave_mm_nt<1, TP3>(ww, AAK + it * 16 * 72, 72, VT + nt0 * 16 * 72, 72, L, fr, fq);
#pragma unroll
      for (int q = 0; q < TP3; ++q) *(LAS f32x4*)(WW + (it * 16 + fr) * 68 + (nt0 + q) * 16 + 4 * fq) = ww[0][q]; }
    __syncthreads();
    { constexpr int RQ = L / 4, NV4 = RQ / 4; const int col = tid >> 2, qd = tid & 3, cidx = col & 63; const bool isA = col < 64; const float eg = EGM[cidx];
      float x[RQ]; f32x4 aq[3][NV4];
#pragma unroll
      for (int i = 0; i < RQ; ++i) { const int tt = qd * RQ + i; x[i] = isA ? bf2f(AT[tt * 72 + cidx]) * eg : WW[tt * 68 + cidx]; }
      const LAS float* ap = AAB + qd * RQ;
#pragma unroll
      for (int k = 0; k < NV4; ++k) { aq[0][k] = *(const LAS f32x4*)(ap + 4 * k); aq[1][k] = *(const LAS f32x4*)(ap + 68 + 4 * k); }
      if constexpr (!(DRY && (LOCAL_SKIP & 1))) SubstQ<0, L>::run(x, aq, ap);
      LAS bf16_t* dst = (isA ? APT : U0T) + cidx * 72 + qd * RQ;
#pragma unroll
      for (int t8 = 0; t8 < RQ; t8 += 8) { u32x4 p; p.x = pk2(x[t8], x[t8 + 1]); p.y = pk2(x[t8 + 2], x[t8 + 3]); p.z = pk2(x[t8 + 4], x[t8 + 5]); p.w = pk2(x[t8 + 6], x[t8 + 7]); *(LAS u32x4*)(dst + t8) = p; } }
    __syncthreads();
    { const int mt = w >> 1, nt0 = (w & 1) * 2;
      f32x4 pp[1][2], qt[1][2];
#pragma unroll
      for (int q = 0; q < 2; ++q) { pp[0][q] = (f32x4){0.f, 0.f, 0.f, 0.f}; qt[0][q] = pp[0][q]; }
      wave_mm_nt<1, 2>(pp, BHT + mt * 16 * 72, 72, APT + nt0 * 16 * 72, 72, L, fr, fq);
      wave_mm_nt<1, 2>(qt, U0T + mt * 16 * 72, 72, BHT + nt0 * 16 * 72, 72, L, fr, fq); wave_mm_nt<1, 2>(qt, VT + mt * 16 * 72, 72, KHT + nt0 * 16 * 72, 72, L, fr, fq);
      constexpr int TP5 = NIT / 2; const int it = (w * TP5) / 4, rn0 = (w * TP5) % 4;
      f32x4 rp[1][TP5], y0[1][TP5];
#pragma unroll
      for (int q = 0; q < TP5; ++q) { const int j = (rn0 + q) * 16 + 4 * fq; const u32x2 rw = *(const LAS u32x2*)(RT + (it * 16 + fr) * 72 + j); const f32x4 e4 = *(const LAS f32x4*)(EGM + j);
          rp[0][q] = (f32x4){bflo(rw.x) * e4[0], bfhi(rw.x) * e4[1], bflo(rw.y) * e4[2], bfhi(rw.y) * e4[3]}; y0[0][q] = (f32x4){0.f, 0.f, 0.f, 0.f}; }
      wave_mm_nt<1, TP5>(rp, ARB + it * 16 * 72, 72, APT + rn0 * 16 * 72, 72, L, fr, fq);
      wave_mm_nt<1, TP5>(y0, ARB + it * 16 * 72, 72, U0T + rn0 * 16 * 72, 72, L, fr, fq); wave_mm_nt<1, TP5>(y0, ARK + it * 16 * 72, 72, VT + rn0 * 16 * 72, 72, L, fr, fq);
      if constexpr (!SAMPLE) {
          bf16_t* PP = (bf16_t*)(F.ws + WS_REC + ((size_t)c * 16 + h) * REC_B); bf16_t* QQ = PP + 4096;
#pragma unroll
          for (int q = 0; q < 2; ++q) { const int n0 = (nt0 + q) * 16 + 4 * fq; u32x2 p; p.x = pk2(pp[0][q][0], pp[0][q][1]); p.y = pk2(pp[0][q][2], pp[0][q][3]);
              *(u32x2*)(PP + (mt * 16 + fr) * 64 + pperm(n0)) = p;
              p.x = pk2(qt[0][q][0], qt[0][q][1]); p.y = pk2(qt[0][q][2], qt[0][q][3]); *(u32x2*)(QQ + (mt * 16 + fr) * 64 + n0) = p; }
#pragma unroll
          for (int q = 0; q < TP5; ++q) { const size_t row = (size_t)(r0 + it * 16 + fr); const int n0 = (rn0 + q) * 16 + 4 * fq; u32x2 p;
              p.x = pk2(rp[0][q][0], rp[0][q][1]); p.y = pk2(rp[0][q][2], rp[0][q][3]); if constexpr (DRY) asm volatile("" :: "v"(p.x), "v"(p.y)); else *(u32x2*)(RKV + row * 3072 + 1024 + h * 64 + n0) = p;
              p.x = pk2(y0[0][q][0], y0[0][q][1]); p.y = pk2(y0[0][q][2], y0[0][q][3]); if constexpr (DRY) asm volatile("" :: "v"(p.x), "v"(p.y)); else *(u32x2*)(RKV + row * 3072 + h * 64 + n0) = p; }
      } else {
          __syncthreads();
          LAS bf16_t* PL = (LAS bf16_t*)(F.lds + RL_PL); LAS bf16_t* RLs = (LAS bf16_t*)(F.lds + RL_RL); LAS float* Y0L = (LAS float*)(F.lds + RL_Y0L); LAS float* QTL = (LAS float*)(F.lds + RL_QTL); LAS bf16_t* Sl = (LAS bf16_t*)(F.lds + RL_S);
#pragma unroll
          for (int q = 0; q < 2; ++q) { const int n0 = (nt0 + q) * 16 + 4 * fq; u32x2 p; p.x = pk2(pp[0][q][0], pp[0][q][1]); p.y = pk2(pp[0][q][2], pp[0][q][3]);
              *(LAS u32x2*)(PL + (mt * 16 + fr) * 72 + n0) = p; *(LAS f32x4*)(QTL + (mt * 16 + fr) * 68 + n0) = qt[0][q]; }
#pragma unroll
          for (int q = 0; q < TP5; ++q) { const int n0 = (rn0 + q) * 16 + 4 * fq; u32x2 p; p.x = pk2(rp[0][q][0], rp[0][q][1]); p.y = pk2(rp[0][q][2], rp[0][q][3]);
              *(LAS u32x2*)(RLs + (it * 16 + fr) * 72 + n0) = p; *(LAS f32x4*)(Y0L + (it * 16 + fr) * 68 + n0) = y0[0][q]; }
          const int sb = c - 256; const float* sin_ = F.in[I_SWKV] + (((size_t)m * 32 + sb) * 16 + h) * 4096; float* sout = F.out + O_WKVS + (((size_t)m * 32 + sb) * 16 + h) * 4096;
          for (int it2 = tid; it2 < 64 * 16; it2 += NT) { const int i = it2 >> 4, j4 = (it2 & 15) * 4; const f32x4 sv = *(const f32x4*)(sin_ + i * 64 + j4); u32x2 p; p.x = pk2(sv[0], sv[1]); p.y = pk2(sv[2], sv[3]); *(LAS u32x2*)(Sl + i * 72 + j4) = p; }
          __syncthreads();
          if (w < 2) { f32x4 y[1][4];
#pragma unroll
              for (int q = 0; q < 4; ++q) y[0][q] = *(const LAS f32x4*)(Y0L + (w * 16 + fr) * 68 + q * 16 + 4 * fq);
              wave_mm_nt<1, 4>(y, RLs + w * 16 * 72, 72, Sl, 72, 64, fr, fq);
              rwkv_out_epilogue<DRY>(F, m, y[0], (size_t)(r0 + w * 16 + fr), h, fq); }
          else if (w < 6) { const int mi = w - 2; f32x4 tl[1][4];
#pragma unroll
              for (int q = 0; q < 4; ++q) { const int j = q * 16 + 4 * fq; const f32x4 sv = *(const f32x4*)(sin_ + (mi * 16 + fr) * 64 + j), gl4 = *(const LAS f32x4*)(GLV + j), qv = *(const LAS f32x4*)(QTL + (mi * 16 + fr) * 68 + j);
                  tl[0][q] = (f32x4){__expf(gl4[0]) * sv[0] + qv[0], __expf(gl4[1]) * sv[1] + qv[1], __expf(gl4[2]) * sv[2] + qv[2], __expf(gl4[3]) * sv[3] + qv[3]}; }
              wave_mm_nt<1, 4>(tl, Sl + mi * 16 * 72, 72, PL, 72, 64, fr, fq);
#pragma unroll
              for (int q = 0; q < 4; ++q) *(f32x4*)(sout + (mi * 16 + fr) * 64 + q * 16 + 4 * fq) = tl[0][q]; }
      }
    }
}

constexpr int SC_GRP = 4, SC_CH = 8192 + 2048 + 256, SC_BUF = SC_GRP * SC_CH;
__device__ __forceinline__ void rwkv_scan_phase(Frame& F, int layer) {
    const int tid = otid(); const int lane = tid & 63, m = layer >> 1; const int b = blockIdx.x;
    if (b >= 64) return;
    const int h = b >> 2, sl = b & 3;
    const unsigned char* REC = F.ws + WS_REC;
    constexpr int NV = SC_BUF / 16;
    constexpr int NPT = (NV + NT - 1) / NT;
    constexpr int DEPTH = 4;
    struct RegSet { u32x4 v[NPT]; };
    RegSet sets[DEPTH];
    unsigned poff[NPT], pdst[NPT];
#pragma unroll
    for (int q = 0; q < NPT; ++q) { int v = tid + q * NT; v = v < NV ? v : NV - 1; const int cc = v / (SC_CH / 16), o = (v % (SC_CH / 16)) * 16;
        poff[q] = (unsigned)(cc * 16 * REC_B + o + (o >= 10240 ? 6144 : (o >= 8192 ? sl * 2048 : 0))); pdst[q] = (unsigned)(v * 16); }
    auto issue = [&](int g, RegSet& st) { const unsigned char* gb = REC + ((size_t)(g * SC_GRP) * 16 + h) * REC_B;
#pragma unroll
        for (int q = 0; q < NPT; ++q) st.v[q] = *(const u32x4*)(gb + poff[q]); };
    auto commit = [&](int buf, const RegSet& st) {
#pragma unroll
        for (int q = 0; q < NPT; ++q) *(LAS u32x4*)(F.lds + buf * SC_BUF + pdst[q]) = st.v[q]; };
    const int ci = lane & 15, q4 = lane >> 4, i = 16 * sl + ci;
    f32x4 T[4];
#pragma unroll
    for (int mm = 0; mm < 4; ++mm) T[mm] = (f32x4){0.f, 0.f, 0.f, 0.f};
    bf16_t* TST = (bf16_t*)(F.ws + WS_TST);
    constexpr int NG = 256 / SC_GRP;
    static_assert(NG % DEPTH == 0, "scan groups vs prefetch depth");
    issue(0, sets[0]);
#pragma unroll
    for (int d = 1; d < DEPTH; ++d) issue(d, sets[d]);
    commit(0, sets[0]);
    for (int g0 = 0; g0 < NG; g0 += DEPTH) {
#pragma unroll
        for (int dd = 0; dd < DEPTH; ++dd) { const int g = g0 + dd;
        if (g + DEPTH < NG) issue(g + DEPTH, sets[dd]);
        __syncthreads();
        if (F.wave == 0) {
            const LAS unsigned char* base = F.lds + (g & 1) * SC_BUF;
#pragma unroll 1
            for (int cc = 0; cc < SC_GRP; ++cc) { const int c = g * SC_GRP + cc; const LAS unsigned char* cb = base + cc * SC_CH;
                bf16_t* tdst = TST + (((size_t)c * 16 + h) * 64 + i) * 64;
                bf16x8 Tf[2];
#pragma unroll
                for (int mm = 0; mm < 4; ++mm) { u32x2 p; p.x = pk2(T[mm][0], T[mm][1]); p.y = pk2(T[mm][2], T[mm][3]); *(u32x2*)(tdst + 16 * mm + 4 * q4) = p;
                    Tf[mm >> 1][(mm & 1) * 4 + 0] = (short)(p.x & 0xffffu); Tf[mm >> 1][(mm & 1) * 4 + 1] = (short)(p.x >> 16); Tf[mm >> 1][(mm & 1) * 4 + 2] = (short)(p.y & 0xffffu); Tf[mm >> 1][(mm & 1) * 4 + 3] = (short)(p.y >> 16); }
#pragma unroll
                for (int mm = 0; mm < 4; ++mm) { const int j = 16 * mm + 4 * q4; const f32x4 gv = *(const LAS f32x4*)(cb + 10240 + j * 4); const u32x2 qv = *(const LAS u32x2*)(cb + 8192 + (ci * 64 + j) * 2);
                    f32x4 acc = (f32x4){gv[0] * T[mm][0] + bflo(qv.x), gv[1] * T[mm][1] + bfhi(qv.x), gv[2] * T[mm][2] + bflo(qv.y), gv[3] * T[mm][3] + bfhi(qv.y)};
#pragma unroll
                    for (int s = 0; s < 2; ++s) { const bf16x8 pf = *(const LAS bf16x8*)(cb + ((16 * mm + ci) * 64 + 32 * s + 8 * q4) * 2); acc = __builtin_amdgcn_mfma_f32_16x16x32_bf16(pf, Tf[s], acc, 0, 0, 0); }
                    T[mm] = acc; } }
        }
        __syncthreads();
        if (g + 1 < NG) commit((g + 1) & 1, sets[(dd + 1) % DEPTH]);
        }
    }
    if (F.wave == 0) { float* outp = F.out + O_WKVP + ((size_t)m * 16 + h) * 4096 + (size_t)i * 64;
#pragma unroll
        for (int mm = 0; mm < 4; ++mm) *(f32x4*)(outp + 16 * mm + 4 * q4) = T[mm]; }
}

template <bool DRY = false> __device__ __forceinline__ void rwkv_output_phase(Frame& F, int layer) {
    const int tid = otid(); const int lane = tid & 63, fr = lane & 15, fq = lane >> 4, m = layer >> 1;
    const bf16_t* RKV = (const bf16_t*)(F.ws + WS_RKV); const bf16_t* TST = (const bf16_t*)(F.ws + WS_TST);
    const int gw = F.vcu * NWAVES + F.wave, NGW = F.G * NWAVES;
    for (int u = gw; u < 256 * 16 * 4; u += NGW) { const int it = u & 3, h = (u >> 2) & 15, c = u >> 6;
        const size_t row = (size_t)(64 * c + 16 * it + fr); const bf16_t* ts = TST + ((size_t)c * 16 + h) * 4096;
        f32x4 y[4];
#pragma unroll
        for (int nt = 0; nt < 4; ++nt) { const u32x2 yv = *(const u32x2*)(RKV + row * 3072 + h * 64 + 16 * nt + 4 * fq); y[nt] = (f32x4){bflo(yv.x), bfhi(yv.x), bflo(yv.y), bfhi(yv.y)}; }
#pragma unroll
        for (int s = 0; s < 2; ++s) { const bf16x8 xa = *(const bf16x8*)(RKV + row * 3072 + 1024 + h * 64 + 32 * s + 8 * fq);
#pragma unroll
            for (int nt = 0; nt < 4; ++nt) { const bf16x8 yb = *(const bf16x8*)(ts + (16 * nt + fr) * 64 + 32 * s + 8 * fq); y[nt] = __builtin_amdgcn_mfma_f32_16x16x32_bf16(yb, xa, y[nt], 0, 0, 0); } }
        rwkv_out_epilogue<DRY>(F, m, y, row, h, fq);
    }
}

#define GRID_BAR() xcd_barrier(bar)
#ifndef PHASE_MASK
#define PHASE_MASK 0xffffffffu
#endif
#define PH(k) if (PHASE_MASK & (1u << (k)))
#ifndef REP_MASK
#define REP_MASK 0u
#endif
#define REP(k) (((REP_MASK) >> (k)) & 1u)
#ifndef LOCAL_SKIP
#define LOCAL_SKIP 0
#endif
#ifndef EXTRA_BARS
#define EXTRA_BARS 0
#endif
template <int layer> __device__ __forceinline__ void layer_body(Frame& F, const XcdBarrier& bar) {
    unsigned char* ws = F.ws; unsigned char* ar = ws + WS_ARENA;
    bf16_t* XN = (bf16_t*)(ws + WS_XN);
    const float* MOD = (const float*)(ws + WS_MOD);
    constexpr int m = layer >> 1; const float* modl = MOD + (size_t)layer * NSEQ * 6144;
    PH(1) for (int rep = 0; rep <= (int)REP(1); ++rep) if (layer > 0) convert_layer_weights(F, layer);
    if constexpr ((layer & 1) == 0) {
        PH(2) for (int rep = 0; rep <= (int)REP(2); ++rep) norm_pass<0>(F, layer);
        GRID_BAR();
        PH(3) { using GC = pg8::Geo<D, D, D, 30, 0, 1 << 20, 0>; pg8::Gemm<GC> g{XN, (const bf16_t*)(ar + AR_WIN), nullptr}; pg8::StaticOrder S; S.init(M, ABIN, F.G, (int)blockIdx.x);
          pg8::EpiBf16<0> E{(bf16_t*)(ws + WS_Z), ABIN};
          pg8::gemm_phase<pg8::EpiBf16<0>, pg8::StaticOrder, GC, true, true>(F.lds, g, S, E);
          if (REP(3)) { pg8::EpiNull<true> EN; pg8::gemm_phase<pg8::EpiNull<true>, pg8::StaticOrder, GC, true, true>(F.lds, g, S, EN); } }
        GRID_BAR();
        PH(4) for (int rep = 0; rep <= (int)REP(4); ++rep) for (int u = F.vcu; u < NCHUNK * 8; u += F.G) { const int c = u >> 3, hh = u & 7;
            if (c < 256) { if (hh < 4) ab_summary_unit<64, false>(F, layer, c, hh); else ab_summary_unit<64, true>(F, layer, c, hh - 4); }
            else { if (hh < 4) ab_summary_unit<32, false>(F, layer, c, hh); else ab_summary_unit<32, true>(F, layer, c, hh - 4); } }
        GRID_BAR();
        PH(5) { if (REP(5)) ab_scan<true>(F, layer); ab_scan<false>(F, layer); }
        GRID_BAR();
        PH(6) for (int rep = 0; rep <= (int)REP(6); ++rep) for (int u = F.vcu; u < NCHUNK * 8; u += F.G) { const int c = u >> 3, hh = u & 7;
            if (c < 256) { if (hh < 4) ab_output_unit<64, false>(F, layer, c, hh); else ab_output_unit<64, true>(F, layer, c, hh - 4); }
            else { if (hh < 4) ab_output_unit<32, false>(F, layer, c, hh); else ab_output_unit<32, true>(F, layer, c, hh - 4); } }
        GRID_BAR();
        PH(7) { using GC = pg8::Geo<D, D, D, 30, 0, 1 << 20, 0>; pg8::Gemm<GC> g{XN, (const bf16_t*)(ar + AR_WOUT), nullptr}; pg8::StaticOrder S; S.init(M, D, F.G, (int)blockIdx.x);
          pg8::EpiRes E{F.out, modl, 2048};
          pg8::gemm_phase<pg8::EpiRes, pg8::StaticOrder, GC, true, true>(F.lds, g, S, E);
          if (REP(7)) { pg8::EpiNull<false> EN; pg8::gemm_phase<pg8::EpiNull<false>, pg8::StaticOrder, GC, true, true>(F.lds, g, S, EN); } }
        GRID_BAR();
    } else {
        PH(8) for (int rep = 0; rep <= (int)REP(8); ++rep) norm_pass<1>(F, layer);
        GRID_BAR();
        PH(9) { using GC = pg8::Geo<D, 2048, 2048, 30, 0, 16, -4096>; pg8::Gemm<GC> g{XN, (const bf16_t*)(ar + AR_WC1), (const bf16_t*)(ws + WS_PREVS)}; pg8::StaticOrder S; S.init(M, 4096, F.G, (int)blockIdx.x);
          pg8::EpiRkv E{(bf16_t*)(ws + WS_RKV), (bf16_t*)(ws + WS_LO), (m == 0) ? (bf16_t*)(ws + WS_VFIRST) : nullptr};
          pg8::gemm_phase<pg8::EpiRkv, pg8::StaticOrder, GC, true, true>(F.lds, g, S, E);
          if (REP(9)) { pg8::EpiNull<true> EN; pg8::gemm_phase<pg8::EpiNull<true>, pg8::StaticOrder, GC, true, true>(F.lds, g, S, EN); } }
        GRID_BAR();
        PH(10) { using GC = pg8::Geo<D, 256, 256, 2, 256, 1 << 20, 0>; pg8::Gemm<GC> g{(const bf16_t*)(ws + WS_LO), (const bf16_t*)(ar + AR_WC2), nullptr}; pg8::StaticOrder S; S.init(M, 4096, F.G, (int)blockIdx.x);
          pg8::EpiLora2 E{(bf16_t*)(ws + WS_WLOG), XN, (bf16_t*)(ws + WS_G), (bf16_t*)(ws + WS_RKV), (m == 1) ? (const bf16_t*)(ws + WS_VFIRST) : nullptr,
                          F.in[I_RW0] + m * D, F.in[I_RA0] + m * D, F.in[I_RV0]};
          pg8::gemm_phase<pg8::EpiLora2, pg8::StaticOrder, GC, true, true>(F.lds, g, S, E);
          if (REP(10)) { pg8::EpiNull<false> EN; pg8::gemm_phase<pg8::EpiNull<false>, pg8::StaticOrder, GC, true, true>(F.lds, g, S, EN); } }
        GRID_BAR();
        PH(11) { if (REP(11)) for (int u = F.vcu; u < NCHUNK * 16; u += F.G) { const int c = u >> 4, hh = u & 15; if (c < 256) rwkv_local_unit<64, true>(F, layer, c, hh); else rwkv_local_unit<32, true>(F, layer, c, hh); }
          for (int u = F.vcu; u < NCHUNK * 16; u += F.G) { const int c = u >> 4, hh = u & 15; if (c < 256) rwkv_local_unit<64>(F, layer, c, hh); else rwkv_local_unit<32>(F, layer, c, hh); } }
        GRID_BAR();
        PH(17) for (int rep = 0; rep <= (int)REP(17); ++rep) rwkv_scan_phase(F, layer);
        GRID_BAR();
        PH(18) { if (REP(18)) rwkv_output_phase<true>(F, layer); rwkv_output_phase<false>(F, layer); }
        GRID_BAR();
        PH(12) { using GC = pg8::Geo<3072, D, D, 30, 0, 1 << 20, 0>; pg8::Gemm<GC> g{(const bf16_t*)(ws + WS_RKV), (const bf16_t*)(ar + AR_WO), nullptr}; pg8::StaticOrder S; S.init(M, D, F.G, (int)blockIdx.x);
          pg8::EpiRes E{F.out, modl, 2048};
          pg8::gemm_phase<pg8::EpiRes, pg8::StaticOrder, GC, true, true>(F.lds, g, S, E);
          if (REP(12)) { pg8::EpiNull<false> EN; pg8::gemm_phase<pg8::EpiNull<false>, pg8::StaticOrder, GC, true, true>(F.lds, g, S, EN); } }
        GRID_BAR();
    }
    PH(13) for (int rep = 0; rep <= (int)REP(13); ++rep) norm_pass<2>(F, layer);
    GRID_BAR();
    PH(14) { using GC = pg8::Geo<D, D, D, 30, 0, 1 << 20, 0>; pg8::Gemm<GC> g{XN, (const bf16_t*)(ar + AR_W1), nullptr}; pg8::StaticOrder S; S.init(M, DFF, F.G, (int)blockIdx.x);
      pg8::EpiBf16<1> E{(bf16_t*)(ws + WS_H), DFF};
      pg8::gemm_phase<pg8::EpiBf16<1>, pg8::StaticOrder, GC, true, true>(F.lds, g, S, E);
          if (REP(14)) { pg8::EpiNull<true> EN; pg8::gemm_phase<pg8::EpiNull<true>, pg8::StaticOrder, GC, true, true>(F.lds, g, S, EN); } }
    GRID_BAR();
    PH(15) { using GC = pg8::Geo<DFF, DFF, DFF, 30, 0, 1 << 20, 0>; pg8::Gemm<GC> g{(const bf16_t*)(ws + WS_H), (const bf16_t*)(ar + AR_W2), nullptr}; pg8::StaticOrder S; S.init(M, D, F.G, (int)blockIdx.x);
      pg8::EpiRes E{F.out, modl, 5120};
      for (int xb = 0; xb < EXTRA_BARS; ++xb) GRID_BAR();
      pg8::gemm_phase<pg8::EpiRes, pg8::StaticOrder, GC, true, true>(F.lds, g, S, E);
          if (REP(15)) { pg8::EpiNull<false> EN; pg8::gemm_phase<pg8::EpiNull<false>, pg8::StaticOrder, GC, true, true>(F.lds, g, S, EN); } }
    GRID_BAR();
}

__global__ void __launch_bounds__(NT, 2) fwd_kernel(Args args) {
    extern __shared__ __attribute__((aligned(16))) unsigned char lds[];
    Frame F;
    F.lds = (LAS unsigned char*)lds; F.MISC = (volatile LAS unsigned*)(F.lds + MISC_OFF);
    F.wave = __builtin_amdgcn_readfirstlane(threadIdx.x >> 6);
    F.G = gridDim.x; { const int bx = blockIdx.x; F.vcu = (F.G % 8 == 0) ? (bx % 8) * (F.G / 8) + bx / 8 : bx; }
    F.in = args.in; F.out = args.out; F.ws = args.ws;
    for (int u = threadIdx.x; u < (LDS_BYTES - LDSCTL_OFF) / 4; u += NT) ((LAS unsigned*)(F.lds + LDSCTL_OFF))[u] = 0u;
    __syncthreads();
    XcdBarrier bar = xcd_barrier_post((unsigned*)(F.ws + WS_CTL) + CW_BAR, F.MISC + 8);
    PH(0) prologue(F);
    GRID_BAR();
    PH(0) mod_phase(F);
    GRID_BAR();
    layer_body<0>(F, bar); layer_body<1>(F, bar); layer_body<2>(F, bar); layer_body<3>(F, bar);
    PH(16) norm_pass<3>(F, 0);
}

extern "C" void kernel_launch(void* const* d_in, const int* in_sizes, int n_in, void* d_out, int out_size, void* d_ws, size_t ws_size, hipStream_t stream) {
    static int grid = 0;
    if (grid == 0) {
        if (n_in != 38 || out_size != 28706816 || ws_size < WS_END) { fprintf(stderr, "kernel_launch: unexpected problem (n_in %d, out %d, ws %zu; need ws >= %zu)\n", n_in, out_size, ws_size, (size_t)WS_END); grid = -1; return; }
        int dev = 0, cus = 0, per_cu = 0;
        if (hipGetDevice(&dev) != hipSuccess || hipDeviceGetAttribute(&cus, hipDeviceAttributeMultiprocessorCount, dev) != hipSuccess) { grid = -1; return; }
        if (hipFuncSetAttribute((const void*)fwd_kernel, hipFuncAttributeMaxDynamicSharedMemorySize, LDS_BYTES) != hipSuccess) { fprintf(stderr, "kernel_launch: hipFuncSetAttribute failed\n"); grid = -1; return; }
        if (hipOccupancyMaxActiveBlocksPerMultiprocessor(&per_cu, (const void*)fwd_kernel, NT, LDS_BYTES) != hipSuccess || per_cu < 1) { fprintf(stderr, "kernel_launch: occupancy query says %d\n", per_cu); per_cu = 1; }
        (void)hipGetLastError();
        grid = cus;
    }
    if (grid < 0) return;
    (void)hipMemsetAsync((char*)d_ws + WS_CTL, 0, ZERO_BYTES, stream);
    Args a{};
    for (int i = 0; i < 38; ++i) a.in[i] = (const float*)d_in[i];
    a.out = (float*)d_out; a.ws = (unsigned char*)d_ws;
    void* kargs[] = {&a};
    hipError_t e = hipLaunchCooperativeKernel((const void*)fwd_kernel, dim3(grid), dim3(NT), kargs, LDS_BYTES, stream);
    if (e != hipSuccess) fprintf(stderr, "kernel_launch: cooperative launch failed: %s (grid %d)\n", hipGetErrorString(e), grid);
}
```

Baseline: 4.574 ms.

## Split-K the decode-row output GEMMs and fuse partial reduction into norm passes

The output-projection and MLP down GEMMs now process only the prompt rows normally. The 1024 sample rows run as a split-K GEMM that writes fp32 partials, and the next norm pass reduces them with the gated residual add, staging the rows in LDS. The aim is to even out the tail where few large tiles serialise over a long K. Several other changes ride along: a repacked narrower RWKV LoRA weight GEMM (3584 columns instead of 4096) with a remapped epilogue, prefetching of RWKV local-unit inputs into registers, and a new TST layout. The cost is extra fp32 partial traffic and workspace aliasing risk.

Result: faster. 4.424 ms (-3.3%).

```diff
diff --git a/kernel.hip b/kernel.hip
--- a/kernel.hip
+++ b/kernel.hip
@@ -34,6 +34,7 @@
 constexpr size_t WS_TST = WS_R1 + 102 * MiB;
 constexpr size_t WS_REC = WS_R1 + 204 * MiB, WS_BON = WS_R1 + 269 * MiB;
 constexpr int REC_B = 16640;
+constexpr size_t WS_PART = WS_R1 + 136 * MiB;
 constexpr size_t WS_END = WS_R1 + 271 * MiB;
 
 __device__ const double ROPE_REV[32] = {0.15915494309189535, 0.11934937021124886, 0.089499401608891013, 0.067115083005227255, 0.050329212104487035, 0.037741584717419771, 0.028302195830623399, 0.02122365276477766, 0.015915494309189534, 0.011934937021124886, 0.0089499401608891024, 0.0067115083005227253, 0.0050329212104487037, 0.0037741584717419772, 0.0028302195830623399, 0.0021223652764777662, 0.0015915494309189536, 0.0011934937021124885, 0.00089499401608891024, 0.0006711508300522726, 0.00050329212104487033, 0.00037741584717419774, 0.00028302195830623395, 0.00021223652764777661, 0.00015915494309189535, 0.00011934937021124886, 8.9499401608891018e-05, 6.7115083005227254e-05, 5.0329212104487035e-05, 3.7741584717419777e-05, 2.8302195830623396e-05, 2.1223652764777659e-05};
@@ -62,13 +63,14 @@
 __host__ __device__ __forceinline__ void stage_rc(int b, int& R, int& C) { const int st = b / 1024, sb = b % 1024, swz = sb ^ (((sb >> 9) & 1) << 5); R = (st >> 1) * 16 + swz / 64; C = (st & 1) * 32 + (swz % 64) / 2; }
 __host__ __device__ __forceinline__ int perm32(int rho) { const int n = rho >> 4, i = rho & 15; return 8 * (i >> 2) + 4 * n + (i & 3); }
 
-struct Unit { int pm, pn; };
-template <int LDA_, int LDB_, int K_, int GSHIFT_, int GSTRIDE_, int KSPLIT_, int DELTAP_> struct Geo {
-    static constexpr int LDA = LDA_, LDB = LDB_, K = K_, GSHIFT = GSHIFT_, GSTRIDE = GSTRIDE_, KSPLIT = KSPLIT_, DELTAP = DELTAP_;
+struct Unit { int pm, pn, ks; };
+template <int LDA_, int LDB_, int K_, int GSHIFT_, int GSTRIDE_, int KSPLIT_, int DELTAP_, bool SPLIT_ = false> struct Geo {
+    static constexpr int LDA = LDA_, LDB = LDB_, K = K_, GSHIFT = GSHIFT_, GSTRIDE = GSTRIDE_, KSPLIT = KSPLIT_, DELTAP = DELTAP_; static constexpr bool SPLIT = SPLIT_;
 };
 template <class GC> struct Gemm {
     const bf16_t* A; const bf16_t* Bt; const bf16_t* A2s;
-    __device__ __forceinline__ const char* a_base(const Unit& u) const { return (const char*)(A + (size_t)u.pm * BM * GC::LDA + (size_t)(u.pn >> GC::GSHIFT) * GC::GSTRIDE); }
+    __device__ __forceinline__ const char* a_base(const Unit& u) const { return (const char*)(A + (size_t)u.pm * BM * GC::LDA + (size_t)(u.pn >> GC::GSHIFT) * GC::GSTRIDE + (GC::SPLIT ? (size_t)u.ks * GC::K : 0)); }
+    __device__ __forceinline__ const char* b_base(const Unit& u) const { return (const char*)(Bt + (size_t)u.pn * BM * GC::LDB + (GC::SPLIT ? (size_t)u.ks * GC::K : 0)); }
     __device__ __forceinline__ long a_delta(const Unit& u) const {
         if constexpr (GC::KSPLIT >= GC::K / BK) return 0;
         else { if (u.pm < 64) return (long)GC::DELTAP;
@@ -82,7 +84,7 @@
         const long L = (long)i * G + c; if (L >= nwg) return false;
         int wgid = (int)L; { const int q = nwg / NXCD, r = nwg % NXCD, xcd = wgid % NXCD, off = wgid / NXCD; wgid = (xcd < r ? xcd * (q + 1) : r * (q + 1) + (xcd - r) * q) + off; }
         const int nig = WGM * nN, gid = wgid / nig, fm = gid * WGM, gsz = (nM - fm) < WGM ? (nM - fm) : WGM;
-        u.pm = fm + ((wgid % nig) % gsz); u.pn = (wgid % nig) / gsz; return true;
+        u.pm = fm + ((wgid % nig) % gsz); u.pn = (wgid % nig) / gsz; u.ks = 0; return true;
     }
 };
 __device__ __forceinline__ unsigned cvt_pk_bf16(float lo, float hi) { return pk2(lo, hi); }
@@ -97,7 +99,6 @@
         voffA[i] = (unsigned)(R * GC::LDA + C) * 2u; voffB[i] = (unsigned)(Rb * GC::LDB + C) * 2u; }
     constexpr size_t kstep = (size_t)(BK * 2);
     constexpr size_t hstepA = (size_t)HALF * GC::LDA * 2, hstepB = (size_t)HALF * GC::LDB * 2;
-    constexpr size_t tstepB = 2 * hstepB;
     const unsigned ldsw = (unsigned)wid * 1024u;
     const int aoff = lds_byte(wr * 64 + fr, fq * 8), boff = lds_byte(wc * 32 + fr, fq * 8);
 #define PG8_SA(b, h) (((b) * 2 + (h)) * HTB)
@@ -124,7 +125,7 @@
 #pragma unroll
                 for (int n = 0; n < 2; ++n) acc[a][b][m][n] = (f32x4){0.f, 0.f, 0.f, 0.f};
     bf16x8 At[4][2], B0[2][2], B1[2][2];
-    const char* cA = g.a_base(cur); const char* cB = (const char*)g.Bt + (size_t)cur.pn * tstepB; long cD = g.a_delta(cur);
+    const char* cA = g.a_base(cur); const char* cB = g.b_base(cur); long cD = g.a_delta(cur);
     if constexpr (SP2) {
         PG8_STAGE(PG8_SB(0, 0), cB, voffB); PG8_STAGE(PG8_SB(0, 1), cB + hstepB, voffB); PG8_STAGE(PG8_SA(0, 0), cA, voffA); PG8_STAGE(PG8_SA(0, 1), cA + hstepA, voffA);
         if (wr == 1) PG8_BAR;
@@ -140,7 +141,7 @@
     }
     for (;;) {
         const bool has_next = S.next(ui + 1, nxt);
-        const char* nA = has_next ? g.a_base(nxt) : cA; const char* nB = has_next ? (const char*)g.Bt + (size_t)nxt.pn * tstepB : cB;
+        const char* nA = has_next ? g.a_base(nxt) : cA; const char* nB = has_next ? g.b_base(nxt) : cB;
         const long nD = has_next ? g.a_delta(nxt) : cD;
 #pragma unroll 1
         for (int t = 0; t < nt; t += 2) {
@@ -237,9 +238,21 @@
     __device__ __forceinline__ void operator()(const f32x4 (&acc)[2][2][4][2], const Unit& u, int wr, int wc, int fr, int fq) const {
         const int row0 = u.pm * BM + wr * 64 + fr, cin = wc * 32 + 8 * fq;
         if (u.pn < 12) { bf16_t* b2 = (u.pn >= 8) ? vf : nullptr; store_tile_bf16<0>(acc, RKV, 3072, row0, u.pn * BM + cin, b2, 1024, (u.pn - 8) * BM + cin); }
-        else if (u.pn == 12) store_tile_bf16<2>(acc, LO, 1024, row0, cin, nullptr, 0, 0);
-        else if (u.pn == 15) store_tile_bf16<3>(acc, LO, 1024, row0, 768 + cin, nullptr, 0, 0);
-        else store_tile_bf16<0>(acc, LO, 1024, row0, (u.pn - 12) * BM + cin, nullptr, 0, 0);
+        else {
+#pragma unroll
+            for (int bj = 0; bj < 2; ++bj) { const int c = cin + bj * HALF; int dst = -1, act = 0;
+                if (u.pn == 12) { if (c < 64) { dst = c; act = 2; } else if (c < 128) dst = 256 + (c - 64); else if (c < 160) dst = 512 + (c - 128); }
+                else if (c < 160) { dst = 768 + c; act = 3; }
+                if (dst >= 0) {
+#pragma unroll
+                    for (int ai = 0; ai < 2; ++ai)
+#pragma unroll
+                        for (int m = 0; m < 4; ++m) { const size_t r = (size_t)(row0 + ai * HALF + m * 16); f32x4 v0 = acc[ai][bj][m][0], v1 = acc[ai][bj][m][1];
+#pragma unroll
+                            for (int q = 0; q < 4; ++q) { v0[q] = act_apply(v0[q], act); v1[q] = act_apply(v1[q], act); }
+                            u32x4 w; w.x = cvt_pk_bf16(v0[0], v0[1]); w.y = cvt_pk_bf16(v0[2], v0[3]); w.z = cvt_pk_bf16(v1[0], v1[1]); w.w = cvt_pk_bf16(v1[2], v1[3]);
+                            *(u32x4*)(LO + r * 1024 + dst) = w; } } }
+        }
     }
 };
 struct EpiRes {
@@ -294,6 +307,25 @@
         else if (grp == 1) run<1>(acc, u, wr, wc, fr, fq);
         else if (grp == 2) { if (vf != nullptr) run<2>(acc, u, wr, wc, fr, fq); }
         else run<3>(acc, u, wr, wc, fr, fq);
+    }
+};
+struct SplitOrder {
+    int c, splitk;
+    __device__ bool next(int i, Unit& u) const { if (i != 0 || c >= 16 * splitk) return false; const int t = c / splitk; u.pm = 64 + (t >> 2); u.pn = t & 3; u.ks = c % splitk; return true; }
+};
+struct EpiPartial {
+    static constexpr bool PERM = false;
+    float* PART; int splitk;
+    __device__ __forceinline__ void operator()(const f32x4 (&acc)[2][2][4][2], const Unit& u, int wr, int wc, int fr, int fq) const {
+        float* base = PART + ((size_t)(((u.pm - 64) * 4 + u.pn) * splitk + u.ks) << 16) + wc * 32 + 4 * fq;
+#pragma unroll
+        for (int ai = 0; ai < 2; ++ai)
+#pragma unroll
+            for (int m = 0; m < 4; ++m) { float* rp = base + (ai * HALF + wr * 64 + m * 16 + fr) * 256;
+#pragma unroll
+                for (int bj = 0; bj < 2; ++bj)
+#pragma unroll
+                    for (int n = 0; n < 2; ++n) *(f32x4*)(rp + bj * HALF + n * 16) = acc[ai][bj][m][n]; }
     }
 };
 template <bool PERM_> struct EpiNull {
@@ -428,9 +460,11 @@
             transpose_item(wo, D, (bf16_t*)(ar + AR_WO), D, 0, 0, nullptr, 0, scr, r, lane); }
         const int gt = F.vcu * NT + tid, NG = F.G * NT;
         const float* lw1 = F.in[I_RW1] + (size_t)m * D * 64; const float* la1 = F.in[I_RA1] + (size_t)m * D * 64; const float* lv1 = F.in[I_RV1]; const float* lg1 = F.in[I_RG1] + (size_t)m * D * 160;
-        for (int idx = gt; idx < 1024 * 2048; idx += NG) { const int n = idx >> 11, k = idx & 2047, kk = k & 1023, s = n >> 8, nn = n & 255;
-            const float* src = (s == 0) ? lw1 : (s == 1) ? la1 : (s == 2) ? lv1 : lg1; const int ns = (s == 0 || s == 1) ? 64 : (s == 2 ? 32 : 160); const int mi = (s == 0) ? 1 : (s == 1) ? 4 : (s == 2) ? 3 : 5;
-            float v = 0.f; if (nn < ns && !(s == 2 && m == 0)) { const float muv = mu[mi * D + kk]; v = src[(size_t)kk * ns + nn] * (k < 1024 ? 1.f - muv : muv); }
+        for (int idx = gt; idx < 512 * 2048; idx += NG) { const int n = idx >> 11, k = idx & 2047, kk = k & 1023, nn = n & 255;
+            const float* src = nullptr; int ns = 0, mi = 0, nc = 0;
+            if (n < 256) { if (nn < 64) { src = lw1; ns = 64; mi = 1; nc = nn; } else if (nn < 128) { src = la1; ns = 64; mi = 4; nc = nn - 64; } else if (nn < 160 && m == 1) { src = lv1; ns = 32; mi = 3; nc = nn - 128; } }
+            else if (nn < 160) { src = lg1; ns = 160; mi = 5; nc = nn; }
+            float v = 0.f; if (src) { const float muv = mu[mi * D + kk]; v = src[(size_t)kk * ns + nc] * (k < 1024 ? 1.f - muv : muv); }
             wc1[(size_t)(3072 + n) * 2048 + k] = (bf16_t)f2bf(v); }
         bf16_t* wc2 = (bf16_t*)(ar + AR_WC2);
         const float* lw2 = F.in[I_RW2] + (size_t)m * 64 * D; const float* la2 = F.in[I_RA2] + (size_t)m * 64 * D; const float* lv2 = F.in[I_RV2]; const float* lg2 = F.in[I_RG2] + (size_t)m * 160 * D;
@@ -480,35 +514,58 @@
     convert_layer_weights(F, 0);
 }
 
-template <int MODE> __device__ __forceinline__ void norm_pass(Frame& F, int layer) {
-    const int tid = otid(); const int lane = tid & 63; (void)lane;
-    const int gw = F.vcu * NWAVES + F.wave, NGW = F.G * NWAVES; const int m = layer >> 1;
+template <int MODE> __device__ __forceinline__ void norm_row(Frame& F, int layer, int r, f32x4 (&v)[4], const float* MOD, const float* gvec, int lane) {
+    const int m = layer >> 1; const int shoff = (MODE == 2) ? 3072 : 0, scoff = (MODE == 2) ? 4096 : 1024;
+    bf16_t* XN = (bf16_t*)(F.ws + WS_XN); bf16_t* PREVS = (bf16_t*)(F.ws + WS_PREVS);
+    float* xrow = F.out + (size_t)r * D; float s2 = 0.f;
+#pragma unroll
+    for (int j = 0; j < 4; ++j) s2 += (v[j].x * v[j].x + v[j].y * v[j].y) + (v[j].z * v[j].z + v[j].w * v[j].w);
+    const float rstd = 1.f / sqrtf(wave_sum(s2) * (1.f / D) + NORM_EPS);
+    const int seq = seq_of_row(r); const float* mp = MOD + (size_t)seq * 6144;
+#pragma unroll
+    for (int j = 0; j < 4; ++j) { const int c = 4 * lane + 256 * j; const f32x4 g4 = *(const f32x4*)(gvec + c); f32x4 o = v[j] * rstd * g4;
+        if (MODE == 3) { *((f32x4*)xrow + lane + 64 * j) = o; continue; }
+        const f32x4 sc = *(const f32x4*)(mp + scoff + c), sh = *(const f32x4*)(mp + shoff + c);
+        o = o * (1.f + sc) + sh;
+        const unsigned long long pk = (unsigned long long)pk2(o.x, o.y) | ((unsigned long long)pk2(o.z, o.w) << 32);
+        *(unsigned long long*)(XN + (size_t)r * D + c) = pk;
+        if (MODE == 1) {
+            if (r >= MP) { const int t = (r - MP) & 31; if (t < 31) *(unsigned long long*)(PREVS + (size_t)(r - MP + 1) * D + c) = pk;
+                else *(f32x4*)(F.out + O_SHS + ((size_t)m * 32 + ((r - MP) >> 5)) * D + c) = o;
+                if (t == 0) { const f32x4 ss = *(const f32x4*)(F.in[I_SSHIFT] + ((size_t)m * 32 + ((r - MP) >> 5)) * D + c);
+                    *(unsigned long long*)(PREVS + (size_t)(r - MP) * D + c) = (unsigned long long)pk2(ss.x, ss.y) | ((unsigned long long)pk2(ss.z, ss.w) << 32); } }
+            else if (r == MP - 1) *(f32x4*)(F.out + O_SHP + (size_t)m * D + c) = o;
+        } }
+}
+template <int MODE, int PEND = 0> __device__ __forceinline__ void norm_pass(Frame& F, int layer, int player = 0, int pgoff = 0) {
+    const int tid = otid(); const int lane = tid & 63;
+    const int gw = F.vcu * NWAVES + F.wave, NGW = F.G * NWAVES;
     const float* MOD = (const float*)(F.ws + WS_MOD) + (size_t)layer * NSEQ * 6144;
     const float* gvec = (MODE == 3) ? F.in[I_FINALG] : (MODE == 2 ? F.in[I_NMLPG] + layer * D : F.in[I_NMIXG] + layer * D);
-    const int shoff = (MODE == 2) ? 3072 : 0, scoff = (MODE == 2) ? 4096 : 1024;
-    bf16_t* XN = (bf16_t*)(F.ws + WS_XN); bf16_t* PREVS = (bf16_t*)(F.ws + WS_PREVS);
-    for (int r = gw; r < M; r += NGW) {
-        float* xrow = F.out + (size_t)r * D; const f32x4* xr = (const f32x4*)xrow + lane;
-        f32x4 v[4]; float s2 = 0.f;
-#pragma unroll
-        for (int j = 0; j < 4; ++j) { v[j] = xr[64 * j]; s2 += (v[j].x * v[j].x + v[j].y * v[j].y) + (v[j].z * v[j].z + v[j].w * v[j].w); }
-        const float rstd = 1.f / sqrtf(wave_sum(s2) * (1.f / D) + NORM_EPS);
-        const int seq = seq_of_row(r); const float* mp = MOD + (size_t)seq * 6144;
-#pragma unroll
-        for (int j = 0; j < 4; ++j) { const int c = 4 * lane + 256 * j; const f32x4 g4 = *(const f32x4*)(gvec + c); f32x4 o = v[j] * rstd * g4;
-            if (MODE == 3) { *((f32x4*)xrow + lane + 64 * j) = o; continue; }
-            const f32x4 sc = *(const f32x4*)(mp + scoff + c), sh = *(const f32x4*)(mp + shoff + c);
-            o = o * (1.f + sc) + sh;
-            const unsigned long long pk = (unsigned long long)pk2(o.x, o.y) | ((unsigned long long)pk2(o.z, o.w) << 32);
-            *(unsigned long long*)(XN + (size_t)r * D + c) = pk;
-            if (MODE == 1) {
-                if (r >= MP) { const int t = (r - MP) & 31; if (t < 31) *(unsigned long long*)(PREVS + (size_t)(r - MP + 1) * D + c) = pk;
-                    else *(f32x4*)(F.out + O_SHS + ((size_t)m * 32 + ((r - MP) >> 5)) * D + c) = o;
-                    if (t == 0) { const f32x4 ss = *(const f32x4*)(F.in[I_SSHIFT] + ((size_t)m * 32 + ((r - MP) >> 5)) * D + c);
-                        *(unsigned long long*)(PREVS + (size_t)(r - MP) * D + c) = (unsigned long long)pk2(ss.x, ss.y) | ((unsigned long long)pk2(ss.z, ss.w) << 32); } }
-                else if (r == MP - 1) *(f32x4*)(F.out + O_SHP + (size_t)m * D + c) = o;
-            } }
-    }
+    LAS float* xs = (LAS float*)F.lds;
+    if constexpr (PEND > 0) {
+        __syncthreads();
+        const float* gmod = (const float*)(F.ws + WS_MOD) + (size_t)player * NSEQ * 6144 + pgoff;
+#pragma unroll
+        for (int q = 0; q < 2; ++q) { const int idx = tid + q * NT, rr = idx >> 8, c4 = (idx & 255) * 4; const int r = MP + 4 * F.vcu + rr; if (4 * F.vcu + rr < MS) {
+                const int pn = c4 >> 8; const float* pb = (const float*)(F.ws + WS_PART) + ((size_t)((((r >> 8) - 64) * 4 + pn) * PEND) << 16) + (r & 255) * 256 + (c4 & 255);
+                f32x4 acc = (f32x4){0.f, 0.f, 0.f, 0.f};
+#pragma unroll
+                for (int ks = 0; ks < PEND; ++ks) acc += *(const f32x4*)(pb + ((size_t)ks << 16));
+                const f32x4 g4 = *(const f32x4*)(gmod + (size_t)seq_of_row(r) * 6144 + c4); f32x4 x4 = *(const f32x4*)(F.out + (size_t)r * D + c4);
+                x4 = x4 + g4 * acc; *(f32x4*)(F.out + (size_t)r * D + c4) = x4; *(LAS f32x4*)(xs + rr * 1024 + c4) = x4; } }
+        __syncthreads();
+    }
+    for (int r = gw; r < MP; r += NGW) {
+        const f32x4* xr = (const f32x4*)(F.out + (size_t)r * D) + lane; f32x4 v[4];
+#pragma unroll
+        for (int j = 0; j < 4; ++j) v[j] = xr[64 * j];
+        norm_row<MODE>(F, layer, r, v, MOD, gvec, lane);
+    }
+    if (F.wave < 4 && 4 * F.vcu + F.wave < MS) { const int r = MP + 4 * F.vcu + F.wave; f32x4 v[4];
+#pragma unroll
+        for (int j = 0; j < 4; ++j) { if constexpr (PEND > 0) v[j] = *(const LAS f32x4*)(xs + F.wave * 1024 + 4 * lane + 256 * j); else v[j] = *((const f32x4*)(F.out + (size_t)r * D) + lane + 64 * j); }
+        norm_row<MODE>(F, layer, r, v, MOD, gvec, lane); }
 }
 
 template <int MT, int NTT> __device__ __forceinline__ void wave_mm_nt(f32x4 (&acc)[MT][NTT], const LAS bf16_t* X, int ldx, const LAS bf16_t* Y, int ldy, int K, int fr, int fq) {
@@ -740,7 +797,15 @@
         }
     }
 };
-template <int L, bool DRY = false> __device__ __forceinline__ void rwkv_local_unit(Frame& F, int layer, int c, int h) {
+struct RawRegs { u32x4 r, k, v, w, a; };
+__device__ __forceinline__ void rwkv_load_raw(Frame& F, int u, int tid, RawRegs& raw) {
+    const int c = u >> 4, h = u & 15; int r0, pos0; chunk_geom(c, r0, pos0); const int L = c < 256 ? 64 : 32; int t = tid >> 3; t = t < L ? t : 0;
+    const bf16_t* RKV = (const bf16_t*)(F.ws + WS_RKV); const bf16_t* WLOG = (const bf16_t*)(F.ws + WS_WLOG); const bf16_t* AA = (const bf16_t*)(F.ws + WS_XN);
+    const size_t row = (size_t)(r0 + t); const int col = h * 64 + 8 * (tid & 7);
+    raw.r = *(const u32x4*)(RKV + row * 3072 + col); raw.k = *(const u32x4*)(RKV + row * 3072 + 1024 + col); raw.v = *(const u32x4*)(RKV + row * 3072 + 2048 + col);
+    raw.w = *(const u32x4*)(WLOG + row * D + col); raw.a = *(const u32x4*)(AA + row * D + col);
+}
+template <int L, bool DRY = false> __device__ __forceinline__ void rwkv_local_unit(Frame& F, int layer, int c, int h, RawRegs& raw, int unext) {
     const int tid = otid(); const int lane = tid & 63, fr = lane & 15, fq = lane >> 4, w = F.wave;
     constexpr int NIT = L / 16; constexpr bool SAMPLE = (L == 32);
     const int m = layer >> 1; int r0, pos0; chunk_geom(c, r0, pos0);
@@ -754,8 +819,7 @@
     const int t = tid >> 3, c8 = tid & 7; const bool act = t < L;
     float rr[8], kkv[8], bb[8], kh[8], vv[8];
     if (act) { const size_t row = (size_t)(r0 + t); const int col = h * 64 + 8 * c8;
-        const u32x4 r4 = *(const u32x4*)(RKV + row * 3072 + col), k4 = *(const u32x4*)(RKV + row * 3072 + 1024 + col), v4 = *(const u32x4*)(RKV + row * 3072 + 2048 + col);
-        const u32x4 w4 = *(const u32x4*)(WLOG + row * D + col), a4 = *(const u32x4*)(AA + row * D + col);
+        const u32x4 r4 = raw.r, k4 = raw.k, v4 = raw.v, w4 = raw.w, a4 = raw.a;
         const float* kkp = F.in[I_RKK] + m * D + col; const float* kap = F.in[I_RKA] + m * D + col; const float* rkp = F.in[I_RRK] + m * D + col;
         float ss = 0.f, bon = 0.f;
 #pragma unroll
@@ -768,6 +832,7 @@
 #pragma unroll
         for (int e = 0; e < 8; ++e) { kkv[e] *= inv; bb[e] *= kkv[e]; }
         if (c8 == 0) ((float*)(F.ws + WS_BON))[row * 16 + h] = bon; }
+    if (unext >= 0) rwkv_load_raw(F, unext, tid, raw);
     __syncthreads();
     { constexpr int TE = L / 8; const int j = tid & 63, e8 = tid >> 6; float cs[TE]; float run = 0.f;
 #pragma unroll
@@ -779,7 +844,7 @@
       for (int q = 0; q < 8; ++q) { const float p = PSUM[q * 64 + j]; if (q < e8) off += p; if (q < 4) gm += p; gl += p; }
 #pragma unroll
       for (int q = 0; q < TE; ++q) G[(e8 * TE + q) * 64 + j] = off + cs[q];
-      if (e8 == 0) { GMID[j] = gm; GLV[j] = gl; EGM[j] = __expf(gm); if (!SAMPLE) ((float*)(F.ws + WS_REC + ((size_t)c * 16 + h) * REC_B + 16384))[j] = __expf(gl); } }
+      if (e8 == 0) { GMID[j] = gm; GLV[j] = gl; EGM[j] = __expf(gm); if (!SAMPLE) ((float*)(F.ws + WS_REC + ((size_t)h * 256 + c) * REC_B + 16384))[j] = __expf(gl); } }
     __syncthreads();
     if (act) { float fa[8], fr_[8], fb[8], fk[8];
 #pragma unroll
@@ -846,7 +911,7 @@
       wave_mm_nt<1, TP5>(rp, ARB + it * 16 * 72, 72, APT + rn0 * 16 * 72, 72, L, fr, fq);
       wave_mm_nt<1, TP5>(y0, ARB + it * 16 * 72, 72, U0T + rn0 * 16 * 72, 72, L, fr, fq); wave_mm_nt<1, TP5>(y0, ARK + it * 16 * 72, 72, VT + rn0 * 16 * 72, 72, L, fr, fq);
       if constexpr (!SAMPLE) {
-          bf16_t* PP = (bf16_t*)(F.ws + WS_REC + ((size_t)c * 16 + h) * REC_B); bf16_t* QQ = PP + 4096;
+          bf16_t* PP = (bf16_t*)(F.ws + WS_REC + ((size_t)h * 256 + c) * REC_B); bf16_t* QQ = PP + 4096;
 #pragma unroll
           for (int q = 0; q < 2; ++q) { const int n0 = (nt0 + q) * 16 + 4 * fq; u32x2 p; p.x = pk2(pp[0][q][0], pp[0][q][1]); p.y = pk2(pp[0][q][2], pp[0][q][3]);
               *(u32x2*)(PP + (mt * 16 + fr) * 64 + pperm(n0)) = p;
@@ -897,8 +962,8 @@
     unsigned poff[NPT], pdst[NPT];
 #pragma unroll
     for (int q = 0; q < NPT; ++q) { int v = tid + q * NT; v = v < NV ? v : NV - 1; const int cc = v / (SC_CH / 16), o = (v % (SC_CH / 16)) * 16;
-        poff[q] = (unsigned)(cc * 16 * REC_B + o + (o >= 10240 ? 6144 : (o >= 8192 ? sl * 2048 : 0))); pdst[q] = (unsigned)(v * 16); }
-    auto issue = [&](int g, RegSet& st) { const unsigned char* gb = REC + ((size_t)(g * SC_GRP) * 16 + h) * REC_B;
+        poff[q] = (unsigned)(cc * REC_B + o + (o >= 10240 ? 6144 : (o >= 8192 ? sl * 2048 : 0))); pdst[q] = (unsigned)(v * 16); }
+    auto issue = [&](int g, RegSet& st) { const unsigned char* gb = REC + ((size_t)h * 256 + g * SC_GRP) * REC_B;
 #pragma unroll
         for (int q = 0; q < NPT; ++q) st.v[q] = *(const u32x4*)(gb + poff[q]); };
     auto commit = [&](int buf, const RegSet& st) {
@@ -924,7 +989,7 @@
             const LAS unsigned char* base = F.lds + (g & 1) * SC_BUF;
 #pragma unroll 1
             for (int cc = 0; cc < SC_GRP; ++cc) { const int c = g * SC_GRP + cc; const LAS unsigned char* cb = base + cc * SC_CH;
-                bf16_t* tdst = TST + (((size_t)c * 16 + h) * 64 + i) * 64;
+                bf16_t* tdst = TST + (((size_t)h * 256 + c) * 64 + i) * 64;
                 bf16x8 Tf[2];
 #pragma unroll
                 for (int mm = 0; mm < 4; ++mm) { u32x2 p; p.x = pk2(T[mm][0], T[mm][1]); p.y = pk2(T[mm][2], T[mm][3]); *(u32x2*)(tdst + 16 * mm + 4 * q4) = p;
@@ -950,7 +1015,7 @@
     const bf16_t* RKV = (const bf16_t*)(F.ws + WS_RKV); const bf16_t* TST = (const bf16_t*)(F.ws + WS_TST);
     const int gw = F.vcu * NWAVES + F.wave, NGW = F.G * NWAVES;
     for (int u = gw; u < 256 * 16 * 4; u += NGW) { const int it = u & 3, h = (u >> 2) & 15, c = u >> 6;
-        const size_t row = (size_t)(64 * c + 16 * it + fr); const bf16_t* ts = TST + ((size_t)c * 16 + h) * 4096;
+        const size_t row = (size_t)(64 * c + 16 * it + fr); const bf16_t* ts = TST + ((size_t)h * 256 + c) * 4096;
         f32x4 y[4];
 #pragma unroll
         for (int nt = 0; nt < 4; ++nt) { const u32x2 yv = *(const u32x2*)(RKV + row * 3072 + h * 64 + 16 * nt + 4 * fq); y[nt] = (f32x4){bflo(yv.x), bfhi(yv.x), bflo(yv.y), bfhi(yv.y)}; }
@@ -984,7 +1049,7 @@
     constexpr int m = layer >> 1; const float* modl = MOD + (size_t)layer * NSEQ * 6144;
     PH(1) for (int rep = 0; rep <= (int)REP(1); ++rep) if (layer > 0) convert_layer_weights(F, layer);
     if constexpr ((layer & 1) == 0) {
-        PH(2) for (int rep = 0; rep <= (int)REP(2); ++rep) norm_pass<0>(F, layer);
+        PH(2) for (int rep = 0; rep <= (int)REP(2); ++rep) { if constexpr (layer == 0) norm_pass<0>(F, layer); else norm_pass<0, 16>(F, layer, layer - 1, 5120); }
         GRID_BAR();
         PH(3) { using GC = pg8::Geo<D, D, D, 30, 0, 1 << 20, 0>; pg8::Gemm<GC> g{XN, (const bf16_t*)(ar + AR_WIN), nullptr}; pg8::StaticOrder S; S.init(M, ABIN, F.G, (int)blockIdx.x);
           pg8::EpiBf16<0> E{(bf16_t*)(ws + WS_Z), ABIN};
@@ -1001,15 +1066,18 @@
             if (c < 256) { if (hh < 4) ab_output_unit<64, false>(F, layer, c, hh); else ab_output_unit<64, true>(F, layer, c, hh - 4); }
             else { if (hh < 4) ab_output_unit<32, false>(F, layer, c, hh); else ab_output_unit<32, true>(F, layer, c, hh - 4); } }
         GRID_BAR();
-        PH(7) { using GC = pg8::Geo<D, D, D, 30, 0, 1 << 20, 0>; pg8::Gemm<GC> g{XN, (const bf16_t*)(ar + AR_WOUT), nullptr}; pg8::StaticOrder S; S.init(M, D, F.G, (int)blockIdx.x);
+        PH(7) { using GC = pg8::Geo<D, D, D, 30, 0, 1 << 20, 0>; pg8::Gemm<GC> g{XN, (const bf16_t*)(ar + AR_WOUT), nullptr}; pg8::StaticOrder S; S.init(MP, D, F.G, (int)blockIdx.x);
           pg8::EpiRes E{F.out, modl, 2048};
           pg8::gemm_phase<pg8::EpiRes, pg8::StaticOrder, GC, true, true>(F.lds, g, S, E);
-          if (REP(7)) { pg8::EpiNull<false> EN; pg8::gemm_phase<pg8::EpiNull<false>, pg8::StaticOrder, GC, true, true>(F.lds, g, S, EN); } }
+          if (REP(7)) { pg8::EpiNull<false> EN; pg8::gemm_phase<pg8::EpiNull<false>, pg8::StaticOrder, GC, true, true>(F.lds, g, S, EN); }
+          using GC2 = pg8::Geo<D, D, 256, 30, 0, 1 << 20, 0, true>; pg8::Gemm<GC2> g2{XN, (const bf16_t*)(ar + AR_WOUT), nullptr}; pg8::SplitOrder S2{F.vcu, 4};
+          pg8::EpiPartial E2{(float*)(ws + WS_PART), 4};
+          pg8::gemm_phase<pg8::EpiPartial, pg8::SplitOrder, GC2, true, true>(F.lds, g2, S2, E2); }
         GRID_BAR();
     } else {
-        PH(8) for (int rep = 0; rep <= (int)REP(8); ++rep) norm_pass<1>(F, layer);
-        GRID_BAR();
-        PH(9) { using GC = pg8::Geo<D, 2048, 2048, 30, 0, 16, -4096>; pg8::Gemm<GC> g{XN, (const bf16_t*)(ar + AR_WC1), (const bf16_t*)(ws + WS_PREVS)}; pg8::StaticOrder S; S.init(M, 4096, F.G, (int)blockIdx.x);
+        PH(8) for (int rep = 0; rep <= (int)REP(8); ++rep) norm_pass<1, 16>(F, layer, layer - 1, 5120);
+        GRID_BAR();
+        PH(9) { using GC = pg8::Geo<D, 2048, 2048, 30, 0, 16, -4096>; pg8::Gemm<GC> g{XN, (const bf16_t*)(ar + AR_WC1), (const bf16_t*)(ws + WS_PREVS)}; pg8::StaticOrder S; S.init(M, 3584, F.G, (int)blockIdx.x);
           pg8::EpiRkv E{(bf16_t*)(ws + WS_RKV), (bf16_t*)(ws + WS_LO), (m == 0) ? (bf16_t*)(ws + WS_VFIRST) : nullptr};
           pg8::gemm_phase<pg8::EpiRkv, pg8::StaticOrder, GC, true, true>(F.lds, g, S, E);
           if (REP(9)) { pg8::EpiNull<true> EN; pg8::gemm_phase<pg8::EpiNull<true>, pg8::StaticOrder, GC, true, true>(F.lds, g, S, EN); } }
@@ -1020,31 +1088,38 @@
           pg8::gemm_phase<pg8::EpiLora2, pg8::StaticOrder, GC, true, true>(F.lds, g, S, E);
           if (REP(10)) { pg8::EpiNull<false> EN; pg8::gemm_phase<pg8::EpiNull<false>, pg8::StaticOrder, GC, true, true>(F.lds, g, S, EN); } }
         GRID_BAR();
-        PH(11) { if (REP(11)) for (int u = F.vcu; u < NCHUNK * 16; u += F.G) { const int c = u >> 4, hh = u & 15; if (c < 256) rwkv_local_unit<64, true>(F, layer, c, hh); else rwkv_local_unit<32, true>(F, layer, c, hh); }
-          for (int u = F.vcu; u < NCHUNK * 16; u += F.G) { const int c = u >> 4, hh = u & 15; if (c < 256) rwkv_local_unit<64>(F, layer, c, hh); else rwkv_local_unit<32>(F, layer, c, hh); } }
+        PH(11) { RawRegs raw; const int tid0 = otid(); int u = F.vcu; if (u < NCHUNK * 16) rwkv_load_raw(F, u, tid0, raw);
+          for (; u < NCHUNK * 16; u += F.G) { const int c = u >> 4, hh = u & 15, un = (u + F.G < NCHUNK * 16) ? u + F.G : -1;
+              if (c < 256) rwkv_local_unit<64>(F, layer, c, hh, raw, un); else rwkv_local_unit<32>(F, layer, c, hh, raw, un); } }
         GRID_BAR();
         PH(17) for (int rep = 0; rep <= (int)REP(17); ++rep) rwkv_scan_phase(F, layer);
         GRID_BAR();
         PH(18) { if (REP(18)) rwkv_output_phase<true>(F, layer); rwkv_output_phase<false>(F, layer); }
         GRID_BAR();
-        PH(12) { using GC = pg8::Geo<3072, D, D, 30, 0, 1 << 20, 0>; pg8::Gemm<GC> g{(const bf16_t*)(ws + WS_RKV), (const bf16_t*)(ar + AR_WO), nullptr}; pg8::StaticOrder S; S.init(M, D, F.G, (int)blockIdx.x);
+        PH(12) { using GC = pg8::Geo<3072, D, D, 30, 0, 1 << 20, 0>; pg8::Gemm<GC> g{(const bf16_t*)(ws + WS_RKV), (const bf16_t*)(ar + AR_WO), nullptr}; pg8::StaticOrder S; S.init(MP, D, F.G, (int)blockIdx.x);
           pg8::EpiRes E{F.out, modl, 2048};
           pg8::gemm_phase<pg8::EpiRes, pg8::StaticOrder, GC, true, true>(F.lds, g, S, E);
-          if (REP(12)) { pg8::EpiNull<false> EN; pg8::gemm_phase<pg8::EpiNull<false>, pg8::StaticOrder, GC, true, true>(F.lds, g, S, EN); } }
-        GRID_BAR();
-    }
-    PH(13) for (int rep = 0; rep <= (int)REP(13); ++rep) norm_pass<2>(F, layer);
+          if (REP(12)) { pg8::EpiNull<false> EN; pg8::gemm_phase<pg8::EpiNull<false>, pg8::StaticOrder, GC, true, true>(F.lds, g, S, EN); }
+          using GC2 = pg8::Geo<3072, D, 256, 30, 0, 1 << 20, 0, true>; pg8::Gemm<GC2> g2{(const bf16_t*)(ws + WS_RKV), (const bf16_t*)(ar + AR_WO), nullptr}; pg8::SplitOrder S2{F.vcu, 4};
+          pg8::EpiPartial E2{(float*)(ws + WS_PART), 4};
+          pg8::gemm_phase<pg8::EpiPartial, pg8::SplitOrder, GC2, true, true>(F.lds, g2, S2, E2); }
+        GRID_BAR();
+    }
+    PH(13) for (int rep = 0; rep <= (int)REP(13); ++rep) norm_pass<2, 4>(F, layer, layer, 2048);
     GRID_BAR();
     PH(14) { using GC = pg8::Geo<D, D, D, 30, 0, 1 << 20, 0>; pg8::Gemm<GC> g{XN, (const bf16_t*)(ar + AR_W1), nullptr}; pg8::StaticOrder S; S.init(M, DFF, F.G, (int)blockIdx.x);
       pg8::EpiBf16<1> E{(bf16_t*)(ws + WS_H), DFF};
       pg8::gemm_phase<pg8::EpiBf16<1>, pg8::StaticOrder, GC, true, true>(F.lds, g, S, E);
           if (REP(14)) { pg8::EpiNull<true> EN; pg8::gemm_phase<pg8::EpiNull<true>, pg8::StaticOrder, GC, true, true>(F.lds, g, S, EN); } }
     GRID_BAR();
-    PH(15) { using GC = pg8::Geo<DFF, DFF, DFF, 30, 0, 1 << 20, 0>; pg8::Gemm<GC> g{(const bf16_t*)(ws + WS_H), (const bf16_t*)(ar + AR_W2), nullptr}; pg8::StaticOrder S; S.init(M, D, F.G, (int)blockIdx.x);
+    PH(15) { using GC = pg8::Geo<DFF, DFF, DFF, 30, 0, 1 << 20, 0>; pg8::Gemm<GC> g{(const bf16_t*)(ws + WS_H), (const bf16_t*)(ar + AR_W2), nullptr}; pg8::StaticOrder S; S.init(MP, D, F.G, (int)blockIdx.x);
       pg8::EpiRes E{F.out, modl, 5120};
       for (int xb = 0; xb < EXTRA_BARS; ++xb) GRID_BAR();
       pg8::gemm_phase<pg8::EpiRes, pg8::StaticOrder, GC, true, true>(F.lds, g, S, E);
-          if (REP(15)) { pg8::EpiNull<false> EN; pg8::gemm_phase<pg8::EpiNull<false>, pg8::StaticOrder, GC, true, true>(F.lds, g, S, EN); } }
+      if (REP(15)) { pg8::EpiNull<false> EN; pg8::gemm_phase<pg8::EpiNull<false>, pg8::StaticOrder, GC, true, true>(F.lds, g, S, EN); }
+      using GC2 = pg8::Geo<DFF, DFF, 256, 30, 0, 1 << 20, 0, true>; pg8::Gemm<GC2> g2{(const bf16_t*)(ws + WS_H), (const bf16_t*)(ar + AR_W2), nullptr}; pg8::SplitOrder S2{F.vcu, 16};
+      pg8::EpiPartial E2{(float*)(ws + WS_PART), 16};
+      pg8::gemm_phase<pg8::EpiPartial, pg8::SplitOrder, GC2, true, true>(F.lds, g2, S2, E2); }
     GRID_BAR();
 }
 
@@ -1063,7 +1138,7 @@
     PH(0) mod_phase(F);
     GRID_BAR();
     layer_body<0>(F, bar); layer_body<1>(F, bar); layer_body<2>(F, bar); layer_body<3>(F, bar);
-    PH(16) norm_pass<3>(F, 0);
+    PH(16) norm_pass<3, 16>(F, 0, 3, 5120);
 }
 
 extern "C" void kernel_launch(void* const* d_in, const int* in_sizes, int n_in, void* d_out, int out_size, void* d_ws, size_t ws_size, hipStream_t stream) {
```
